# Performance work log

Hardware: AMD Instinct MI355X
Metric: run time of the kernel (lower is better)

## Reference

```python
"""Hybrid autoregressive decoder trunk: DEPTH pre-norm residual layers. Each layer has a
parallel gated token-mixer block (dilated sliding-window attention | RWKV-7 time mixing |
S5 complex-diagonal SSM + GLU) fed by one combined input projection. The branches are
projected to D_MODEL, merged by per-channel sigmoid gates and passed through one output
projection. A SwiGLU FFN follows, and a final RMSNorm closes the trunk. All mixers are causal.

Inputs: x (BATCH, SEQ, D_MODEL) float32; per-layer parameters stacked on a leading DEPTH axis.
Output: (BATCH, SEQ, D_MODEL).
"""
import math
import jax
import jax.numpy as jnp
from jax import lax

D_MODEL = 1024
BATCH = 8
SEQ = 4096
DEPTH = 2

HEAD_DIM = 64
ATTN_WIDTH = 3 * D_MODEL // 8
ATTN_HEADS = ATTN_WIDTH // HEAD_DIM
ATTN_GROUPS = ((128, 1), (512, 4), (2048, 16))
ATTN_HEADS_PER_GROUP = ATTN_HEADS // len(ATTN_GROUPS)
RWKV_WIDTH = 3 * D_MODEL // 8
RWKV_HEADS = RWKV_WIDTH // HEAD_DIM
DECAY_LORA = 64
AAA_LORA = 64
GATE_LORA = 128
RWKV_IN = 3 * RWKV_WIDTH + DECAY_LORA + AAA_LORA + GATE_LORA
RWKV_SPLITS = (RWKV_WIDTH, 2 * RWKV_WIDTH, 3 * RWKV_WIDTH,
               3 * RWKV_WIDTH + DECAY_LORA, 3 * RWKV_WIDTH + DECAY_LORA + AAA_LORA)
GN_EPS = 64e-5
SSM_WIDTH = D_MODEL // 4
SSM_GROUP_CH = 16
SSM_GROUPS = SSM_WIDTH // SSM_GROUP_CH
SSM_STATE = 64
STEP_MIN = 1e-3
STEP_MAX = 1e-1
N_BRANCH = 3
ATTN_IN = 3 * ATTN_WIDTH
RWKV_OFF = ATTN_IN
SSM_OFF = RWKV_OFF + RWKV_IN
GATE_OFF = SSM_OFF + SSM_WIDTH
N_IN = GATE_OFF + N_BRANCH * D_MODEL
FFN_HIDDEN = ((8 * D_MODEL + 3 * 256 - 1) // (3 * 256)) * 256
NORM_EPS = 1e-6


def rmsnorm(z, gain):
    zf = z.astype(jnp.float32)
    y = zf * lax.rsqrt(jnp.mean(zf * zf, axis=-1, keepdims=True) + NORM_EPS) * gain.astype(jnp.float32)
    return y.astype(z.dtype)


def token_shift(z):
    return jnp.pad(z, ((0, 0), (1, 0), (0, 0)))[:, :-1]


def dilated_window_attention(q, k, v, window, dilation):
    """Causal dilated window: query t attends t - j*dilation, j = 0..window//dilation.
    q, k, v: (B, S, H, E). Returns output (B, S, H, E) and log softmax denominator (B, S, H)."""
    bsz, s, h, e = q.shape
    n_back = window // dilation
    span = n_back * dilation
    s_pad = -(-s // span) * span
    nb = s_pad // span

    def blocks(z):
        z = jnp.pad(z, ((0, 0), (0, s_pad - s), (0, 0), (0, 0)))
        return z.reshape(bsz, nb, n_back, dilation, h, e)

    def with_prev(z):
        prev = jnp.pad(z, ((0, 0), (1, 0), (0, 0), (0, 0), (0, 0), (0, 0)))[:, :-1]
        return jnp.concatenate([prev, z], axis=2)

    qb = blocks(q).astype(jnp.float32)
    kb = with_prev(blocks(k)).astype(jnp.float32)
    vb = with_prev(blocks(v)).astype(jnp.float32)
    scores = jnp.einsum('bnqrhe,bnkrhe->bnrhqk', qb, kb) * (e ** -0.5)
    qi = jnp.arange(n_back)[:, None]
    kj = jnp.arange(2 * n_back)[None, :]
    band = (kj >= qi) & (kj <= qi + n_back)
    has_prev = (jnp.arange(nb) > 0)[:, None, None] | (jnp.arange(2 * n_back) >= n_back)[None, None, :]
    mask = band[None] & has_prev
    scores = jnp.where(mask[None, :, None, None], scores, -jnp.inf)
    mx = jnp.max(scores, axis=-1, keepdims=True)
    p = jnp.exp(scores - mx)
    den = jnp.sum(p, axis=-1, keepdims=True)
    out = jnp.einsum('bnrhqk,bnkrhe->bnqrhe', p / den, vb)
    lse = (mx + jnp.log(den))[..., 0]
    out = out.reshape(bsz, s_pad, h, e)[:, :s]
    lse = jnp.transpose(lse, (0, 1, 4, 2, 3)).reshape(bsz, s_pad, h)[:, :s]
    return out, lse


def dilated_mixture_attention(p_attn):
    """p_attn: (B, S, 3*ATTN_WIDTH) -> (B, S, ATTN_WIDTH). Group outputs weighted by
    their softmax denominators (normalised over groups per position and head slot)."""
    bsz, s, _ = p_attn.shape
    q, k, v = (t.reshape(bsz, s, ATTN_HEADS, HEAD_DIM) for t in jnp.split(p_attn, 3, axis=-1))
    outs, lses = [], []
    for g, (window, dilation) in enumerate(ATTN_GROUPS):
        hs = slice(g * ATTN_HEADS_PER_GROUP, (g + 1) * ATTN_HEADS_PER_GROUP)
        o, lse = dilated_window_attention(q[:, :, hs], k[:, :, hs], v[:, :, hs], window, dilation)
        outs.append(o)
        lses.append(lse)
    alpha = jax.nn.softmax(jnp.stack(lses, axis=0), axis=0)
    o = jnp.concatenate([o_g * alpha[g][..., None] for g, o_g in enumerate(outs)], axis=2)
    return o.reshape(bsz, s, ATTN_WIDTH)


def wkv7_scan(r, w, k, v, a, b):
    """RWKV-7 state recurrence per head, S (value x key):
    S_t = S_{t-1} diag(w_t) + (S_{t-1} a_t) b_t^T + v_t k_t^T,  y_t = S_t r_t.
    All inputs (B, S, H, E) float32; returns (B, S, H, E)."""
    bsz, _, h, e = r.shape

    def step(state, inp):
        r_t, w_t, k_t, v_t, a_t, b_t = inp
        sa = jnp.einsum('bhij,bhj->bhi', state, a_t)
        state = (state * w_t[:, :, None, :] + sa[..., None] * b_t[:, :, None, :]
                 + v_t[..., None] * k_t[:, :, None, :])
        return state, jnp.einsum('bhij,bhj->bhi', state, r_t)

    xs = tuple(jnp.moveaxis(t, 1, 0) for t in (r, w, k, v, a, b))
    _, y = lax.scan(step, jnp.zeros((bsz, h, e, e), jnp.float32), xs)
    return jnp.moveaxis(y, 0, 1)


def rwkv7_time_mix(p_rwkv, shift_mix, w0, w2, a0, a2, g2, k_k, k_a, r_k, ln_w, ln_b):
    """p_rwkv: (B, S, RWKV_IN) = [r | k | v | decay-lora-down | iclr-lora-down | gate-lora-down].
    Returns (B, S, RWKV_WIDTH)."""
    bsz, s, _ = p_rwkv.shape
    z = p_rwkv.astype(jnp.float32)
    z = z + (token_shift(z) - z) * shift_mix
    r, k, v, xw, xa, xg = jnp.split(z, RWKV_SPLITS, axis=-1)
    w = -jax.nn.softplus(-(w0 + jnp.tanh(xw) @ w2)) - 0.5
    decay = jnp.exp(-jnp.exp(w))
    a = jax.nn.sigmoid(a0 + xa @ a2)
    g = jax.nn.sigmoid(xg) @ g2

    def heads(t):
        return t.reshape(bsz, s, RWKV_HEADS, HEAD_DIM)

    kk = heads(k * k_k)
    kk = kk / jnp.maximum(jnp.linalg.norm(kk, axis=-1, keepdims=True), 1e-12)
    k = k * (1.0 + (a - 1.0) * k_a)
    r_h, k_h, v_h, a_h = heads(r), heads(k), heads(v), heads(a)
    y = wkv7_scan(r_h, heads(decay), k_h, v_h, -kk, kk * a_h)
    mu = jnp.mean(y, axis=-1, keepdims=True)
    var = jnp.mean(jnp.square(y - mu), axis=-1, keepdims=True)
    y = ((y - mu) * lax.rsqrt(var + GN_EPS)).reshape(bsz, s, RWKV_WIDTH) * ln_w + ln_b
    bonus = jnp.sum(r_h * k_h * r_k, axis=-1, keepdims=True) * v_h
    return (y + bonus.reshape(bsz, s, RWKV_WIDTH)) * g


def _complex_linear_combine(e1, e2):
    a1r, a1i, b1r, b1i = e1
    a2r, a2i, b2r, b2i = e2
    return (a2r * a1r - a2i * a1i, a2r * a1i + a2i * a1r,
            a2r * b1r - a2i * b1i + b2r, a2r * b1i + a2i * b1r + b2i)


def s5_glu(p_ssm, a_re, a_im, log_step, b_re, b_im, c_re, c_im, d_skip, w_val, w_gate):
    """p_ssm: (B, S, SSM_WIDTH), channels in groups of 16; each group drives one 64-dim
    complex-diagonal state (MIMO). ZOH discretisation, associative scan, y = Re(C x) + D u,
    then GELU and GLU. Returns (B, S, SSM_WIDTH)."""
    bsz, s, _ = p_ssm.shape
    u = p_ssm.astype(jnp.float32).reshape(bsz, s, SSM_GROUPS, SSM_GROUP_CH)
    lam_re = a_re.astype(jnp.float32)
    lam_im = a_im.astype(jnp.float32)
    step = jnp.exp(log_step.astype(jnp.float32))[:, None]
    mag = jnp.exp(lam_re * step)
    ang = lam_im * step
    abar_re, abar_im = mag * jnp.cos(ang), mag * jnp.sin(ang)
    inv = 1.0 / (lam_re * lam_re + lam_im * lam_im)
    f_re = ((abar_re - 1.0) * lam_re + abar_im * lam_im) * inv
    f_im = (abar_im * lam_re - (abar_re - 1.0) * lam_im) * inv
    bbar_re = f_re[..., None] * b_re - f_im[..., None] * b_im
    bbar_im = f_re[..., None] * b_im + f_im[..., None] * b_re
    bu_re = jnp.einsum('bsgc,gpc->bsgp', u, bbar_re)
    bu_im = jnp.einsum('bsgc,gpc->bsgp', u, bbar_im)
    shape = bu_re.shape
    _, _, x_re, x_im = lax.associative_scan(
        _complex_linear_combine,
        (jnp.broadcast_to(abar_re, shape), jnp.broadcast_to(abar_im, shape), bu_re, bu_im),
        axis=1)
    y = (jnp.einsum('bsgp,gcp->bsgc', x_re, c_re) - jnp.einsum('bsgp,gcp->bsgc', x_im, c_im)
         + d_skip.reshape(SSM_GROUPS, SSM_GROUP_CH) * u)
    zg = jax.nn.gelu(y.reshape(bsz, s, SSM_WIDTH))
    return (zg @ w_val) * jax.nn.sigmoid(zg @ w_gate)


def swiglu(u, w_gate_up, w_down):
    a, b = jnp.split(u @ w_gate_up, 2, axis=-1)
    return (jax.nn.silu(a) * b) @ w_down


def setup_inputs(seed: int = 0) -> dict:
    key = jax.random.key(seed)
    ks = iter(jax.random.split(key, 40))
    f32 = jnp.float32

    def nrm(shape, scale):
        return jax.random.normal(next(ks), shape, f32) * scale

    def uni(shape, lo, hi):
        return jax.random.uniform(next(ks), shape, f32, lo, hi)

    L, D = DEPTH, D_MODEL
    G, P, C = SSM_GROUPS, SSM_STATE, SSM_GROUP_CH
    return {
        "x": nrm((BATCH, SEQ, D), 1.0),
        "norm_mix": 1.0 + nrm((L, D), 0.02),
        "w_in": nrm((L, D, N_IN), D ** -0.5),
        "rwkv_shift_mix": uni((L, RWKV_IN), 0.0, 1.0),
        "rwkv_w0": uni((L, RWKV_WIDTH), -6.0, -1.0),
        "rwkv_w2": nrm((L, DECAY_LORA, RWKV_WIDTH), 0.1 * DECAY_LORA ** -0.5),
        "rwkv_a0": nrm((L, RWKV_WIDTH), 0.1),
        "rwkv_a2": nrm((L, AAA_LORA, RWKV_WIDTH), 0.5 * AAA_LORA ** -0.5),
        "rwkv_g2": nrm((L, GATE_LORA, RWKV_WIDTH), GATE_LORA ** -0.5),
        "rwkv_k_k": 0.85 + nrm((L, RWKV_WIDTH), 0.02),
        "rwkv_k_a": 1.0 + nrm((L, RWKV_WIDTH), 0.02),
        "rwkv_r_k": nrm((L, RWKV_HEADS, HEAD_DIM), 0.1),
        "rwkv_ln_w": 1.0 + nrm((L, RWKV_WIDTH), 0.02),
        "rwkv_ln_b": nrm((L, RWKV_WIDTH), 0.02),
        "ssm_a_re": -0.5 + nrm((L, G, P), 0.01),
        "ssm_a_im": jnp.pi * jnp.arange(P, dtype=f32) + nrm((L, G, P), 0.01),
        "ssm_log_step": uni((L, G), math.log(STEP_MIN), math.log(STEP_MAX)),
        "ssm_b_re": nrm((L, G, P, C), (2 * C) ** -0.5),
        "ssm_b_im": nrm((L, G, P, C), (2 * C) ** -0.5),
        "ssm_c_re": nrm((L, G, C, P), P ** -0.5),
        "ssm_c_im": nrm((L, G, C, P), P ** -0.5),
        "ssm_d": nrm((L, SSM_WIDTH), 1.0),
        "ssm_glu_val": nrm((L, SSM_WIDTH, SSM_WIDTH), SSM_WIDTH ** -0.5),
        "ssm_glu_gate": nrm((L, SSM_WIDTH, SSM_WIDTH), SSM_WIDTH ** -0.5),
        "w_branch_attn": nrm((L, ATTN_WIDTH, D), ATTN_WIDTH ** -0.5),
        "w_branch_rwkv": nrm((L, RWKV_WIDTH, D), RWKV_WIDTH ** -0.5),
        "w_branch_ssm": nrm((L, SSM_WIDTH, D), SSM_WIDTH ** -0.5),
        "w_out": nrm((L, D, D), D ** -0.5),
        "norm_ffn": 1.0 + nrm((L, D), 0.02),
        "ffn_w_gate_up": nrm((L, D, 2 * FFN_HIDDEN), D ** -0.5),
        "ffn_w_down": nrm((L, FFN_HIDDEN, D), FFN_HIDDEN ** -0.5),
        "norm_final": 1.0 + nrm((D,), 0.02),
    }


def reference(x, norm_mix, w_in, rwkv_shift_mix, rwkv_w0, rwkv_w2, rwkv_a0, rwkv_a2, rwkv_g2,
              rwkv_k_k, rwkv_k_a, rwkv_r_k, rwkv_ln_w, rwkv_ln_b, ssm_a_re, ssm_a_im, ssm_log_step,
              ssm_b_re, ssm_b_im, ssm_c_re, ssm_c_im, ssm_d, ssm_glu_val, ssm_glu_gate,
              w_branch_attn, w_branch_rwkv, w_branch_ssm, w_out, norm_ffn, ffn_w_gate_up,
              ffn_w_down, norm_final):
    h = x
    for l in range(DEPTH):
        u = rmsnorm(h, norm_mix[l])
        p = u @ w_in[l]
        bsz, s, _ = p.shape
        y_attn = dilated_mixture_attention(p[..., :ATTN_IN]) @ w_branch_attn[l]
        y_rwkv = rwkv7_time_mix(p[..., RWKV_OFF:SSM_OFF], rwkv_shift_mix[l], rwkv_w0[l], rwkv_w2[l],
                                rwkv_a0[l], rwkv_a2[l], rwkv_g2[l], rwkv_k_k[l], rwkv_k_a[l],
                                rwkv_r_k[l], rwkv_ln_w[l], rwkv_ln_b[l]) @ w_branch_rwkv[l]
        y_ssm = s5_glu(p[..., SSM_OFF:GATE_OFF], ssm_a_re[l], ssm_a_im[l], ssm_log_step[l],
                       ssm_b_re[l], ssm_b_im[l], ssm_c_re[l], ssm_c_im[l], ssm_d[l],
                       ssm_glu_val[l], ssm_glu_gate[l]) @ w_branch_ssm[l]
        gates = jax.nn.sigmoid(p[..., GATE_OFF:].astype(jnp.float32)).reshape(bsz, s, N_BRANCH, D_MODEL)
        merged = gates[:, :, 0] * y_attn + gates[:, :, 1] * y_rwkv + gates[:, :, 2] * y_ssm
        h = h + (merged @ w_out[l]).astype(h.dtype)
        u = rmsnorm(h, norm_ffn[l])
        h = h + swiglu(u, ffn_w_gate_up[l], ffn_w_down[l]).astype(h.dtype)
    return rmsnorm(h, norm_final)
```

## Files before the change

kernel.hip:

```cpp
#include <hip/hip_runtime.h>
#include <hip/hip_cooperative_groups.h>
#include <cstdio>
#include <cstdint>
namespace cg = cooperative_groups;
#ifndef ONE_LAUNCH
#define ONE_LAUNCH 1
#endif
namespace pg8 {
#define PG8_LAS __attribute__((address_space(3)))
typedef unsigned short bf16_t;
typedef short bf16x8 __attribute__((ext_vector_type(8)));
typedef float f32x4 __attribute__((ext_vector_type(4)));
typedef float f32x2 __attribute__((ext_vector_type(2)));
typedef unsigned u32x4 __attribute__((ext_vector_type(4)));
typedef unsigned u32x2 __attribute__((ext_vector_type(2)));
constexpr int BM = 256, BK = 64, HALF = 128, HTB = HALF * BK * 2  , STAGE_BYTES = 8 * HTB, NXCD = 8, WGM = 8;

__host__ __device__ __forceinline__ int lds_byte(int r, int c) { const int st = (r >> 4) * 2 + (c >> 5), rr = r & 15, cc = c & 31, ob = rr * 64 + cc * 2; return st * 1024 + (ob ^ (((ob >> 9) & 1) << 5)); }
__host__ __device__ __forceinline__ void stage_rc(int b, int& R, int& C) { const int st = b / 1024, sb = b % 1024, swz = sb ^ (((sb >> 9) & 1) << 5); R = (st >> 1) * 16 + swz / 64; C = (st & 1) * 32 + (swz % 64) / 2; }
__host__ __device__ __forceinline__ int perm32(int rho) { const int n = rho >> 4, i = rho & 15; return 8 * (i >> 2) + 4 * n + (i & 3); }

struct Unit { int pm, pn; };
constexpr size_t EP_XN = 68ull << 20, EP_PS = 132ull << 20, EP_GT = 308ull << 20, EP_SO = 404ull << 20, EP_BR = 421ull << 20;
struct Gemm { const bf16_t* A; const bf16_t* Bt; int N, K, lda; };

struct StaticOrder {
    static constexpr int nM = 128;
    int nN, G, c;
    __host__ __device__ void init(int N, int G_, int c_) { nN = N / BM; G = G_; c = c_; }
    __host__ __device__ bool next(int i, Unit& u) const {
        const int nwg = nM * nN;
        const long L = (long)i * G + c; if (L >= nwg) return false;
        int wgid = (int)L; { const int q = nwg / NXCD, r = nwg % NXCD, xcd = wgid % NXCD, off = wgid / NXCD; wgid = (xcd < r ? xcd * (q + 1) : r * (q + 1) + (xcd - r) * q) + off; }
        const int nig = WGM * nN, gid = wgid / nig, fm = gid * WGM, gsz = (nM - fm) < WGM ? (nM - fm) : WGM;
        u.pm = fm + ((wgid % nig) % gsz); u.pn = (wgid % nig) / gsz; return true;
    }
    __device__ __forceinline__ void a_ready(const Unit&) const {}
    __device__ __forceinline__ void done(const Unit&) const {}
};

__device__ __forceinline__ unsigned cvt_pk_bf16(float lo, float hi) { unsigned r; asm volatile("v_cvt_pk_bf16_f32 %0, %1, %2" : "=v"(r) : "v"(lo), "v"(hi)); return r; }
__device__ __forceinline__ float bf_lo(unsigned w) { return __uint_as_float(w << 16); }
__device__ __forceinline__ float bf_hi(unsigned w) { return __uint_as_float(w & 0xffff0000u); }
__device__ __forceinline__ float sigmoidf_(float x) { return __builtin_amdgcn_rcpf(1.0f + __expf(-x)); }


struct EpiAny;
__device__ __forceinline__ void epi_win(bf16_t* PS, unsigned char* GT, bf16_t* BRW, const f32x4 (&acc)[2][2][4][2], const Unit& u, int wr, int wc, int fr, int fq) {
        const int row0 = u.pm * BM + wr * 64 + fr;
        if (u.pn < 11) {
            const int col0 = u.pn * BM + wc * 32 + 8 * fq;
#pragma unroll
            for (int ai = 0; ai < 2; ++ai)
#pragma unroll
                for (int m = 0; m < 4; ++m) { bf16_t* rowp = PS + (size_t)(row0 + ai * HALF + m * 16) * 2816 + col0;
#pragma unroll
                    for (int bj = 0; bj < 2; ++bj) { const f32x4 v0 = acc[ai][bj][m][0], v1 = acc[ai][bj][m][1];
                        u32x4 w; w.x = cvt_pk_bf16(v0[0], v0[1]); w.y = cvt_pk_bf16(v0[2], v0[3]); w.z = cvt_pk_bf16(v1[0], v1[1]); w.w = cvt_pk_bf16(v1[2], v1[3]);
                        *(u32x4*)(rowp + bj * HALF) = w;
                        if (m == 3 && fr == 15) *(u32x4*)(BRW + (size_t)((row0 + ai * HALF + m * 16) >> 6) * 2816 + col0 + bj * HALF) = w; } }
        } else {
            const int col0 = (u.pn - 11) * BM + wc * 32 + 8 * fq;
#pragma unroll
            for (int ai = 0; ai < 2; ++ai)
#pragma unroll
                for (int m = 0; m < 4; ++m) { unsigned char* rowp = GT + (size_t)(row0 + ai * HALF + m * 16) * 3072 + col0;
#pragma unroll
                    for (int bj = 0; bj < 2; ++bj) { const f32x4 v0 = acc[ai][bj][m][0], v1 = acc[ai][bj][m][1];
                        unsigned q[8];
#pragma unroll
                        for (int k = 0; k < 4; ++k) { q[k] = (unsigned)(sigmoidf_(v0[k]) * 255.0f + 0.5f); q[4 + k] = (unsigned)(sigmoidf_(v1[k]) * 255.0f + 0.5f); }
                        u32x2 w; w.x = q[0] | (q[1] << 8) | (q[2] << 16) | (q[3] << 24); w.y = q[4] | (q[5] << 8) | (q[6] << 16) | (q[7] << 24);
                        *(u32x2*)(rowp + bj * HALF) = w; } }
        }
    }

__device__ __forceinline__ void epi_merge(bf16_t* MG, const unsigned char* GT, int gi, const f32x4 (&acc)[2][2][4][2], const Unit& u, int wr, int wc, int fr, int fq) {
        const int row0 = u.pm * BM + wr * 64 + fr, col0 = u.pn * BM + wc * 32 + 8 * fq;
#pragma unroll
        for (int ai = 0; ai < 2; ++ai)
#pragma unroll
            for (int m = 0; m < 4; ++m) { const size_t r = (size_t)(row0 + ai * HALF + m * 16);
#pragma unroll
                for (int bj = 0; bj < 2; ++bj) { const int c = col0 + bj * HALF;
                    const u32x2 gq = *(const u32x2*)(GT + r * 3072 + gi * 1024 + c);
                    float v[8];
#pragma unroll
                    for (int k = 0; k < 4; ++k) { v[k] = acc[ai][bj][m][0][k] * ((float)((gq.x >> (8 * k)) & 255u) * (1.0f / 255.0f)); v[4 + k] = acc[ai][bj][m][1][k] * ((float)((gq.y >> (8 * k)) & 255u) * (1.0f / 255.0f)); }
                    u32x4* dst = (u32x4*)(MG + r * 1024 + c);
                    if (gi > 0) { const u32x4 p = *dst;
                        v[0] += bf_lo(p.x); v[1] += bf_hi(p.x); v[2] += bf_lo(p.y); v[3] += bf_hi(p.y); v[4] += bf_lo(p.z); v[5] += bf_hi(p.z); v[6] += bf_lo(p.w); v[7] += bf_hi(p.w); }
                    u32x4 w; w.x = cvt_pk_bf16(v[0], v[1]); w.y = cvt_pk_bf16(v[2], v[3]); w.z = cvt_pk_bf16(v[4], v[5]); w.w = cvt_pk_bf16(v[6], v[7]);
                    *dst = w; } }
    }

__device__ __forceinline__ void epi_res(const float* base, float* out, const f32x4 (&acc)[2][2][4][2], const Unit& u, int wr, int wc, int fr, int fq) {
        const int row0 = u.pm * BM + wr * 64 + fr, col0 = u.pn * BM + wc * 32 + 4 * fq;
#pragma unroll
        for (int ai = 0; ai < 2; ++ai)
#pragma unroll
            for (int m = 0; m < 4; ++m) { const size_t off = (size_t)(row0 + ai * HALF + m * 16) * 1024 + col0;
#pragma unroll
                for (int bj = 0; bj < 2; ++bj)
#pragma unroll
                    for (int n = 0; n < 2; ++n) { const f32x4 b = *(const f32x4*)(base + off + bj * HALF + n * 16); *(f32x4*)(out + off + bj * HALF + n * 16) = b + acc[ai][bj][m][n]; } }
    }

template <int MODE> __device__ __forceinline__ void epi_pair(bf16_t* O, int ldo, const f32x4 (&acc)[2][2][4][2], const Unit& u, int wr, int wc, int fr, int fq) {
        const int row0 = u.pm * BM + wr * 64 + fr, col0 = u.pn * HALF + wc * 32 + 8 * fq;
#pragma unroll
        for (int ai = 0; ai < 2; ++ai)
#pragma unroll
            for (int m = 0; m < 4; ++m) { bf16_t* rowp = O + (size_t)(row0 + ai * HALF + m * 16) * ldo + col0;
                float v[8];
#pragma unroll
                for (int n = 0; n < 2; ++n)
#pragma unroll
                    for (int k = 0; k < 4; ++k) { const float a = acc[ai][0][m][n][k], b = acc[ai][1][m][n][k];
                        v[4 * n + k] = (MODE == 0) ? (a * sigmoidf_(a) * b) : (a * sigmoidf_(b)); }
                u32x4 w; w.x = cvt_pk_bf16(v[0], v[1]); w.y = cvt_pk_bf16(v[2], v[3]); w.z = cvt_pk_bf16(v[4], v[5]); w.w = cvt_pk_bf16(v[6], v[7]);
                *(u32x4*)rowp = w; }
    }


struct EpiAny {
    int kind;
    int gi; unsigned char* ws; const float* base; float* out;
    __device__ __forceinline__ bool perm() const { return kind != 2; }
    __device__ __forceinline__ void operator()(const f32x4 (&acc)[2][2][4][2], const Unit& u, int wr, int wc, int fr, int fq) const {
        if (kind == 0) epi_win((bf16_t*)(ws + EP_PS), ws + EP_GT, (bf16_t*)(ws + EP_BR), acc, u, wr, wc, fr, fq);
        else if (kind == 1) epi_merge((bf16_t*)(ws + EP_XN), ws + EP_GT, gi, acc, u, wr, wc, fr, fq);
        else if (kind == 2) epi_res(base, out, acc, u, wr, wc, fr, fq);
        else if (kind == 3) epi_pair<0>((bf16_t*)(ws + EP_PS), 2816, acc, u, wr, wc, fr, fq);
        else epi_pair<1>((bf16_t*)(ws + EP_SO), 256, acc, u, wr, wc, fr, fq);
    }
};

template <class Epi, class Sched, bool ALIGN_EPI = false>
__device__ __forceinline__ void gemm_phase(PG8_LAS unsigned char* lds, const Gemm g, const Sched& S, const Epi& E) {
    int tid_ = threadIdx.x; asm volatile("" : "+v"(tid_));
    const int tid = tid_, wid = __builtin_amdgcn_readfirstlane(tid >> 6), lane = tid & 63, wr = wid >> 2, wc = wid & 3, fr = lane & 15, fq = lane >> 4;
    const int K = g.K, lda = g.lda, nt = K / BK;
    unsigned voffA[2], voffB[2];
#pragma unroll
    for (int i = 0; i < 2; ++i) { int R, C; stage_rc(tid * 16 + i * 8192, R, C); const int Rb = E.perm() ? ((R & ~31) + perm32(R & 31)) : R;
        voffA[i] = (unsigned)(R * lda + C) * 2u; voffB[i] = (unsigned)(Rb * K + C) * 2u; }
    const size_t kstep = (size_t)(BK * 2);
    const size_t hstepA = (size_t)HALF * lda * 2, hstepB = (size_t)HALF * K * 2;
    const size_t tstepA = 2 * hstepA, tstepB = 2 * hstepB;
    const unsigned ldsw = (unsigned)wid * 1024u;
    const int aoff = lds_byte(wr * 64 + fr, fq * 8), boff = lds_byte(wc * 32 + fr, fq * 8);
#define PG8_SA(b, h) (((b) * 2 + (h)) * HTB)
#define PG8_SB(b, h) ((4 + (b) * 2 + (h)) * HTB)
#define PG8_STAGE(bufoff, gbase, voff) do { _Pragma("unroll") for (int _i = 0; _i < 2; ++_i) \
        __builtin_amdgcn_global_load_lds((const unsigned*)((const char*)(gbase) + (voff)[_i]), (PG8_LAS unsigned*)(lds + (bufoff) + ldsw + _i * 8192), 16, 0, 0); } while (0)
#define PG8_LDA(dst, b, h) do { _Pragma("unroll") for (int m = 0; m < 4; ++m) _Pragma("unroll") for (int k = 0; k < 2; ++k) dst[m][k] = *(const PG8_LAS bf16x8*)(lds + PG8_SA(b, h) + aoff + m * 2048 + k * 1024); } while (0)
#define PG8_LDB(dst, b, h) do { _Pragma("unroll") for (int n = 0; n < 2; ++n) _Pragma("unroll") for (int k = 0; k < 2; ++k) dst[n][k] = *(const PG8_LAS bf16x8*)(lds + PG8_SB(b, h) + boff + n * 2048 + k * 1024); } while (0)
#define PG8_MMA(ai, bj, At, Bt) do { __builtin_amdgcn_s_setprio(1); _Pragma("unroll") for (int m = 0; m < 4; ++m) _Pragma("unroll") for (int n = 0; n < 2; ++n) _Pragma("unroll") for (int k = 0; k < 2; ++k) \
        acc[ai][bj][m][n] = __builtin_amdgcn_mfma_f32_16x16x32_bf16(Bt[n][k], At[m][k], acc[ai][bj][m][n], 0, 0, 0); __builtin_amdgcn_s_setprio(0); } while (0)
#define PG8_WAIT_V(n) asm volatile("s_waitcnt vmcnt(" #n ")" ::: "memory")
#define PG8_WAIT_L(n) asm volatile("s_waitcnt lgkmcnt(" #n ")" ::: "memory")
#define PG8_BAR __builtin_amdgcn_s_barrier()
#define PG8_SCHED __builtin_amdgcn_sched_barrier(0)
    Unit cur, nxt; int ui = 0;
    if (!S.next(0, cur)) return;
    f32x4 acc[2][2][4][2];
#pragma unroll
    for (int a = 0; a < 2; ++a)
#pragma unroll
        for (int b = 0; b < 2; ++b)
#pragma unroll
            for (int m = 0; m < 4; ++m)
#pragma unroll
                for (int n = 0; n < 2; ++n) acc[a][b][m][n] = (f32x4){0.f, 0.f, 0.f, 0.f};
    bf16x8 At[4][2], B0[2][2], B1[2][2];
    const char* cA = (const char*)g.A + (size_t)cur.pm * tstepA; const char* cB = (const char*)g.Bt + (size_t)cur.pn * tstepB;
    S.a_ready(cur);
    PG8_STAGE(PG8_SB(0, 0), cB, voffB); PG8_STAGE(PG8_SB(0, 1), cB + hstepB, voffB); PG8_STAGE(PG8_SA(0, 0), cA, voffA); PG8_STAGE(PG8_SA(0, 1), cA + hstepA, voffA);
    if (wr == 1) PG8_BAR;
    PG8_WAIT_V(2); PG8_BAR;
    PG8_STAGE(PG8_SB(1, 0), cB + kstep, voffB); PG8_STAGE(PG8_SA(1, 0), cA + kstep, voffA); PG8_STAGE(PG8_SB(1, 1), cB + hstepB + kstep, voffB);
    PG8_WAIT_V(6); PG8_BAR;
    for (;;) {
        const bool has_next = S.next(ui + 1, nxt);
        const char* nA = has_next ? (const char*)g.A + (size_t)nxt.pm * tstepA : cA; const char* nB = has_next ? (const char*)g.Bt + (size_t)nxt.pn * tstepB : cB;
        for (int t = 0; t < nt; t += 2) {
            const bool last = (t == nt - 2);
            const char* a1 = cA + (size_t)(t + 1) * kstep;
            const char* a2 = last ? nA : cA + (size_t)(t + 2) * kstep; const char* b2 = last ? nB : cB + (size_t)(t + 2) * kstep;
            const char* a3 = a2 + kstep; const char* b3 = b2 + kstep;
            if (last && has_next) S.a_ready(nxt);
            PG8_LDB(B0, 0, 0); PG8_LDB(B1, 0, 1); PG8_SCHED; PG8_LDA(At, 0, 0); PG8_STAGE(PG8_SA(1, 1), a1 + hstepA, voffA);
            PG8_WAIT_V(8); PG8_WAIT_L(0); PG8_BAR; PG8_MMA(0, 0, At, B0); PG8_MMA(0, 1, At, B1); PG8_BAR; PG8_SCHED;
            PG8_LDA(At, 0, 1); PG8_STAGE(PG8_SB(0, 0), b2, voffB); PG8_STAGE(PG8_SB(0, 1), b2 + hstepB, voffB); PG8_STAGE(PG8_SA(0, 0), a2, voffA);
            PG8_WAIT_V(8); PG8_WAIT_L(0); PG8_BAR; PG8_MMA(1, 0, At, B0); PG8_MMA(1, 1, At, B1); PG8_BAR; PG8_SCHED;
            PG8_LDB(B0, 1, 0); PG8_LDB(B1, 1, 1); PG8_SCHED; PG8_LDA(At, 1, 0); PG8_STAGE(PG8_SA(0, 1), a2 + hstepA, voffA);
            PG8_WAIT_V(8); PG8_WAIT_L(0); PG8_BAR; PG8_MMA(0, 0, At, B0); PG8_MMA(0, 1, At, B1); PG8_BAR; PG8_SCHED;
            PG8_LDA(At, 1, 1); PG8_STAGE(PG8_SB(1, 0), b3, voffB); PG8_STAGE(PG8_SB(1, 1), b3 + hstepB, voffB); PG8_STAGE(PG8_SA(1, 0), a3, voffA);
            PG8_WAIT_V(8); PG8_WAIT_L(0); PG8_BAR; PG8_MMA(1, 0, At, B0); PG8_MMA(1, 1, At, B1); PG8_BAR; PG8_SCHED;
        }
        if constexpr (ALIGN_EPI) { if (wr == 0) PG8_BAR; }
        E(acc, cur, wr, wc, fr, fq); S.done(cur);
        if (!has_next) break;
#pragma unroll
        for (int a = 0; a < 2; ++a)
#pragma unroll
            for (int b = 0; b < 2; ++b)
#pragma unroll
                for (int m = 0; m < 4; ++m)
#pragma unroll
                    for (int n = 0; n < 2; ++n) acc[a][b][m][n] = (f32x4){0.f, 0.f, 0.f, 0.f};
        cur = nxt; cA = nA; cB = nB; ++ui;
        if constexpr (ALIGN_EPI) { if (wr == 1) PG8_BAR; }
    }
    PG8_WAIT_V(0);
    if constexpr (!ALIGN_EPI) { if (wr == 0) PG8_BAR; }
    PG8_BAR;
#undef PG8_SA
#undef PG8_SB
#undef PG8_STAGE
#undef PG8_LDA
#undef PG8_LDB
#undef PG8_MMA
#undef PG8_WAIT_V
#undef PG8_WAIT_L
#undef PG8_BAR
#undef PG8_SCHED
}
}
constexpr int NWAVES = 8, NTHREADS = 512;
constexpr int BATCH = 8, SEQ = 4096, T = BATCH * SEQ, D = 1024, DEPTH = 2;
constexpr int NIN = 5888, PSW = 2816, NGATE = 3072, FFH = 2816;
constexpr int C_Q = 0, C_K = 384, C_V = 768, C_RW = 1152, C_LORA = 2304, C_SSM = 2560;
constexpr float NORM_EPS = 1e-6f, GN_EPS = 64e-5f;

constexpr size_t MiB = 1u << 20;
constexpr size_t WS_CTL = 0, CTL_ZERO_BYTES = 1 * MiB;
constexpr size_t WS_W = 1 * MiB, W_LAYER = 33 * MiB;
constexpr size_t WO_IN = 0, WO_BA = 12 * MiB, WO_BR = WO_BA + 768 * 1024, WO_BS = WO_BR + 768 * 1024, WO_OUT = 14 * MiB, WO_GU = 16 * MiB, WO_DN = 27 * MiB, WO_GLU = 32 * MiB + 512 * 1024,
                 WO_W2 = WO_GLU + 256 * 1024, WO_A2 = WO_W2 + 48 * 1024, WO_G2 = WO_A2 + 48 * 1024;
constexpr size_t WS_XN = 68 * MiB;
constexpr size_t WS_PS = 132 * MiB;
constexpr size_t WS_GT = 308 * MiB;
constexpr size_t WS_SO = 404 * MiB;
constexpr size_t WS_LSE = 420 * MiB;
constexpr size_t WS_SCR = 421 * MiB;
constexpr size_t WS_BR = WS_SCR;
constexpr size_t WS_RMC = WS_SCR + 3 * MiB;
constexpr size_t WS_RNT = WS_RMC + 24 * MiB;
constexpr size_t WS_REM = WS_RNT + 24 * MiB;
constexpr size_t WS_RGL = WS_REM + 24 * MiB;
static_assert(WS_RGL + 1 * MiB <= 512 * MiB, "scratch map");
constexpr size_t WS_END = 512 * MiB;

constexpr int LDS_BYTES = 147456;
constexpr int MISC_OFF = LDS_BYTES - 128;
constexpr int CW_BAR = 4096;

#define GAS __attribute__((address_space(1)))
#define LAS __attribute__((address_space(3)))
typedef unsigned short bf16;
typedef unsigned v4u __attribute__((ext_vector_type(4)));
typedef unsigned v2u __attribute__((ext_vector_type(2)));
typedef float f32x4 __attribute__((ext_vector_type(4)));
#define LDS_WAIT() asm volatile("s_waitcnt lgkmcnt(0)" ::: "memory")
#define VM_WAIT() asm volatile("s_waitcnt vmcnt(0)" ::: "memory")
__device__ __forceinline__ unsigned f2bf(float f) { unsigned u = __builtin_bit_cast(unsigned, f); return (u + 0x7fffu + ((u >> 16) & 1u)) >> 16; }
__device__ __forceinline__ unsigned pk2(float lo, float hi) { return f2bf(lo) | (f2bf(hi) << 16); }
__device__ __forceinline__ float bf2f(bf16 b) { return __uint_as_float((unsigned)b << 16); }
__device__ __forceinline__ float bflo(unsigned w) { return __uint_as_float(w << 16); }
__device__ __forceinline__ float bfhi(unsigned w) { return __uint_as_float(w & 0xffff0000u); }
template <int M> __device__ __forceinline__ float shx(float v) { static_assert(M < 32, "shx: xor mask inside a 32-lane half"); return __int_as_float(__builtin_amdgcn_ds_swizzle(__float_as_int(v), (M << 10) | 0x1f)); }
__device__ __forceinline__ float xsum32(float v) { auto r = __builtin_amdgcn_permlane32_swap(__float_as_uint(v), __float_as_uint(v), false, false); return __uint_as_float(r[0]) + __uint_as_float(r[1]); }
__device__ __forceinline__ float xmax32(float v) { auto r = __builtin_amdgcn_permlane32_swap(__float_as_uint(v), __float_as_uint(v), false, false); return fmaxf(__uint_as_float(r[0]), __uint_as_float(r[1])); }
__device__ __forceinline__ float wave_sum(float v) { v += shx<1>(v); v += shx<2>(v); v += shx<4>(v); v += shx<8>(v); v += shx<16>(v); return xsum32(v); }
__device__ __forceinline__ float sigm(float x) { return 1.0f / (1.0f + __expf(-x)); }

struct Args { const float* in[32]; float* out; unsigned char* ws; int ph_lo, ph_hi; };

typedef __attribute__((address_space(4))) const unsigned char* kptr_t;
struct KA {
    kptr_t p;
    typedef const float* cfptr_t; typedef float* fptr_t; typedef unsigned char* ucptr_t;
    __device__ __forceinline__ const float* in(int i) const { return *(const __attribute__((address_space(4))) cfptr_t*)(p + 8 * i); }
    __device__ __forceinline__ float* out() const { return *(const __attribute__((address_space(4))) fptr_t*)(p + 256); }
    __device__ __forceinline__ unsigned char* ws() const { return *(const __attribute__((address_space(4))) ucptr_t*)(p + 264); }
};
static_assert(sizeof(Args) == 280, "Args layout");

struct Ctx {
    unsigned char* lds; unsigned char* ws; float* out;
    int tid, lane, wave, G, bid;
};

__device__ __forceinline__ void tr_item(const float* W, int ldw, int K, int nblk, bf16* WT, int goff, float* scr, int item, int lane) {
    const int kb = item / nblk, nb = item % nblk, k0 = 64 * kb, n0 = 32 * nb;
#pragma unroll 8
    for (int i = 0; i < 32; ++i) { const int kk = 2 * i + (lane >> 5); scr[kk * 33 + (lane & 31)] = W[(size_t)(k0 + kk) * ldw + n0 + (lane & 31)]; }
    LDS_WAIT(); asm volatile("" ::: "memory");
    const int c = lane & 7;
#pragma unroll
    for (int j = 0; j < 4; ++j) { const int n = (lane >> 3) + 8 * j; const float* s = scr + (8 * c) * 33 + n;
        v4u o; o.x = pk2(s[0 * 33], s[1 * 33]); o.y = pk2(s[2 * 33], s[3 * 33]); o.z = pk2(s[4 * 33], s[5 * 33]); o.w = pk2(s[6 * 33], s[7 * 33]);
        const int nn = n0 + n; const int drow = goff < 0 ? nn : ((nn >> 7) * 256 + goff + (nn & 127));
        *(v4u*)(WT + (size_t)drow * K + k0 + 8 * c) = o; }
    LDS_WAIT(); asm volatile("" ::: "memory");
}

__device__ __forceinline__ void phase_prep(const KA& A, const Ctx& F) {
    float* scr = (float*)(F.lds + F.wave * 16384);
    const int gw = F.bid * NWAVES + F.wave, NGW = F.G * NWAVES;
    constexpr int NM = 13;
    constexpr int cnt[NM] = {16 * 184, 6 * 32, 6 * 32, 4 * 32, 16 * 32, 16 * 88, 16 * 88, 44 * 32, 4 * 8, 4 * 8, 12, 12, 24};
    constexpr int per_layer = cnt[0] + cnt[1] + cnt[2] + cnt[3] + cnt[4] + cnt[5] + cnt[6] + cnt[7] + cnt[8] + cnt[9] + cnt[10] + cnt[11] + cnt[12];
    for (int it = gw; it < DEPTH * per_layer; it += NGW) {
        const int l = it / per_layer; int r = it % per_layer;
        unsigned char* wl = F.ws + WS_W + (size_t)l * W_LAYER;
        if (r < cnt[0]) { tr_item(A.in(2) + (size_t)l * D * NIN, NIN, D, NIN / 32, (bf16*)(wl + WO_IN), -1, scr, r, F.lane); continue; } r -= cnt[0];
        if (r < cnt[1]) { tr_item(A.in(24) + (size_t)l * 384 * D, D, 384, D / 32, (bf16*)(wl + WO_BA), -1, scr, r, F.lane); continue; } r -= cnt[1];
        if (r < cnt[2]) { tr_item(A.in(25) + (size_t)l * 384 * D, D, 384, D / 32, (bf16*)(wl + WO_BR), -1, scr, r, F.lane); continue; } r -= cnt[2];
        if (r < cnt[3]) { tr_item(A.in(26) + (size_t)l * 256 * D, D, 256, D / 32, (bf16*)(wl + WO_BS), -1, scr, r, F.lane); continue; } r -= cnt[3];
        if (r < cnt[4]) { tr_item(A.in(27) + (size_t)l * D * D, D, D, D / 32, (bf16*)(wl + WO_OUT), -1, scr, r, F.lane); continue; } r -= cnt[4];
        if (r < cnt[5]) { tr_item(A.in(29) + (size_t)l * D * 2 * FFH, 2 * FFH, D, FFH / 32, (bf16*)(wl + WO_GU), 0, scr, r, F.lane); continue; } r -= cnt[5];
        if (r < cnt[6]) { tr_item(A.in(29) + (size_t)l * D * 2 * FFH + FFH, 2 * FFH, D, FFH / 32, (bf16*)(wl + WO_GU), 128, scr, r, F.lane); continue; } r -= cnt[6];
        if (r < cnt[7]) { tr_item(A.in(30) + (size_t)l * FFH * D, D, FFH, D / 32, (bf16*)(wl + WO_DN), -1, scr, r, F.lane); continue; } r -= cnt[7];
        if (r < cnt[8]) { tr_item(A.in(22) + (size_t)l * 256 * 256, 256, 256, 8, (bf16*)(wl + WO_GLU), 0, scr, r, F.lane); continue; } r -= cnt[8];
        if (r < cnt[9]) { tr_item(A.in(23) + (size_t)l * 256 * 256, 256, 256, 8, (bf16*)(wl + WO_GLU), 128, scr, r, F.lane); continue; } r -= cnt[9];
        if (r < cnt[10]) { tr_item(A.in(5) + (size_t)l * 64 * 384, 384, 64, 12, (bf16*)(wl + WO_W2), -1, scr, r, F.lane); continue; } r -= cnt[10];
        if (r < cnt[11]) { tr_item(A.in(7) + (size_t)l * 64 * 384, 384, 64, 12, (bf16*)(wl + WO_A2), -1, scr, r, F.lane); continue; } r -= cnt[11];
        tr_item(A.in(8) + (size_t)l * 128 * 384, 384, 128, 12, (bf16*)(wl + WO_G2), -1, scr, r, F.lane);
    }
}

template <bool OUT_F32> __device__ __forceinline__ void phase_rmsnorm(const KA& A, const Ctx& F, const float* src, const float* gain, void* dst) {
    const int gw = F.bid * NWAVES + F.wave, NGW = F.G * NWAVES;
    f32x4 gv[4];
#pragma unroll
    for (int j = 0; j < 4; ++j) gv[j] = *((const f32x4*)gain + F.lane + 64 * j);
    for (int m = gw; m < T; m += NGW) {
        const f32x4* xr = (const f32x4*)(src + (size_t)m * D) + F.lane;
        f32x4 v[4]; float s = 0.f;
#pragma unroll
        for (int j = 0; j < 4; ++j) { v[j] = xr[64 * j]; s += (v[j].x * v[j].x + v[j].y * v[j].y) + (v[j].z * v[j].z + v[j].w * v[j].w); }
        const float rs = 1.0f / sqrtf(wave_sum(s) * (1.0f / D) + NORM_EPS);
        if (OUT_F32) {
            f32x4* o = (f32x4*)((float*)dst + (size_t)m * D) + F.lane;
#pragma unroll
            for (int j = 0; j < 4; ++j) o[64 * j] = v[j] * rs * gv[j];
        } else {
            v2u* o = (v2u*)((bf16*)dst + (size_t)m * D) + F.lane;
#pragma unroll
            for (int j = 0; j < 4; ++j) { const f32x4 y = v[j] * rs * gv[j]; v2u w; w.x = pk2(y.x, y.y); w.y = pk2(y.z, y.w); o[64 * j] = w; }
        }
    }
}
__device__ __forceinline__ void attn_v1(const KA& A, const Ctx& F, int blk, int nblk) {
    bf16* PS = (bf16*)(F.ws + WS_PS); float* LSE = (float*)(F.ws + WS_LSE);
#pragma unroll 1
    for (int item = blk * NTHREADS + F.tid; item < T * 12; item += nblk * NTHREADS) {
        const int hf = item & 1, it2 = item >> 1;
        const int h = it2 / T, bt = it2 % T, t = bt % SEQ;
        const int g = h >> 1, dil = (g == 0) ? 1 : (g == 1 ? 4 : 16);
        unsigned qp_[16]; float o[32];
        { const v4u* qp = (const v4u*)(PS + (size_t)bt * PSW + C_Q + h * 64 + hf * 32);
#pragma unroll
          for (int c = 0; c < 4; ++c) { const v4u w = qp[c]; qp_[4 * c + 0] = w.x; qp_[4 * c + 1] = w.y; qp_[4 * c + 2] = w.z; qp_[4 * c + 3] = w.w; } }
#pragma unroll
        for (int c = 0; c < 32; ++c) o[c] = 0.f;
        float mx = -1e30f, l = 0.f;
#pragma unroll 1
        for (int j = 0; j <= 128; ++j) {
            const int tk = t - j * dil; if (tk < 0) break;
            const size_t rowk = (size_t)(bt - j * dil) * PSW;
            const v4u* kp = (const v4u*)(PS + rowk + C_K + h * 64 + hf * 32); const v4u* vp = (const v4u*)(PS + rowk + C_V + h * 64 + hf * 32);
            float s = 0.f;
#pragma unroll
            for (int c = 0; c < 4; ++c) { const v4u w = kp[c];
                s += bflo(qp_[4 * c + 0]) * bflo(w.x) + bfhi(qp_[4 * c + 0]) * bfhi(w.x) + bflo(qp_[4 * c + 1]) * bflo(w.y) + bfhi(qp_[4 * c + 1]) * bfhi(w.y)
                   + bflo(qp_[4 * c + 2]) * bflo(w.z) + bfhi(qp_[4 * c + 2]) * bfhi(w.z) + bflo(qp_[4 * c + 3]) * bflo(w.w) + bfhi(qp_[4 * c + 3]) * bfhi(w.w); }
            s += shx<1>(s);
            s *= 0.125f;
            const float mn = fmaxf(mx, s), cf = __expf(mx - mn), p = __expf(s - mn);
            l = l * cf + p; mx = mn;
#pragma unroll
            for (int c = 0; c < 4; ++c) { const v4u w = vp[c];
                o[8 * c + 0] = o[8 * c + 0] * cf + p * bflo(w.x); o[8 * c + 1] = o[8 * c + 1] * cf + p * bfhi(w.x); o[8 * c + 2] = o[8 * c + 2] * cf + p * bflo(w.y); o[8 * c + 3] = o[8 * c + 3] * cf + p * bfhi(w.y);
                o[8 * c + 4] = o[8 * c + 4] * cf + p * bflo(w.z); o[8 * c + 5] = o[8 * c + 5] * cf + p * bfhi(w.z); o[8 * c + 6] = o[8 * c + 6] * cf + p * bflo(w.w); o[8 * c + 7] = o[8 * c + 7] * cf + p * bfhi(w.w); }
        }
        const float il = 1.0f / l;
        v4u* op = (v4u*)(PS + (size_t)bt * PSW + C_Q + h * 64 + hf * 32);
#pragma unroll
        for (int c = 0; c < 4; ++c) { v4u w; w.x = pk2(o[8 * c + 0] * il, o[8 * c + 1] * il); w.y = pk2(o[8 * c + 2] * il, o[8 * c + 3] * il); w.z = pk2(o[8 * c + 4] * il, o[8 * c + 5] * il); w.w = pk2(o[8 * c + 6] * il, o[8 * c + 7] * il); op[c] = w; }
        if (hf == 0) LSE[(size_t)bt * 6 + h] = mx + __logf(l);
    }
}
__device__ __forceinline__ void attn_finalize(const KA& A, const Ctx& F) {
    bf16* PS = (bf16*)(F.ws + WS_PS); const float* LSE = (const float*)(F.ws + WS_LSE);
    for (int item = F.bid * NTHREADS + F.tid; item < T * 48; item += F.G * NTHREADS) {
        const int bt = item / 48, r = item % 48, h = r >> 3, c = r & 7, j = h & 1;
        const float l0 = LSE[(size_t)bt * 6 + j], l1 = LSE[(size_t)bt * 6 + 2 + j], l2 = LSE[(size_t)bt * 6 + 4 + j], lm = LSE[(size_t)bt * 6 + h];
        const float mx = fmaxf(l0, fmaxf(l1, l2));
        const float al = __expf(lm - mx) / (__expf(l0 - mx) + __expf(l1 - mx) + __expf(l2 - mx));
        v4u* p = (v4u*)(PS + (size_t)bt * PSW + C_Q + h * 64) + c; v4u w = *p;
        w.x = pk2(bflo(w.x) * al, bfhi(w.x) * al); w.y = pk2(bflo(w.y) * al, bfhi(w.y) * al); w.z = pk2(bflo(w.z) * al, bfhi(w.z) * al); w.w = pk2(bflo(w.w) * al, bfhi(w.w) * al);
        *p = w;
    }
}

__device__ __forceinline__ void rwkv_v1(const KA& A, const Ctx& F, int l, int b, int h) {
    constexpr int CH = 32;
    bf16* PS = (bf16*)(F.ws + WS_PS);
    float* L = (float*)F.lds;
    float* ZR = L, *ZK = L + CH * 64, *ZV = L + 2 * CH * 64, *ZX = L + 3 * CH * 64;
    float* WD = ZX + CH * 256, *KA = WD + CH * 64, *KB = KA + CH * 64, *GG = KB + CH * 64, *YB = GG + CH * 64, *BON = YB + CH * 64, *PREV = BON + 64;
    const float* mix = A.in(3) + (size_t)l * 1408;
    const float* w0 = A.in(4) + l * 384, *w2 = A.in(5) + (size_t)l * 64 * 384, *a0 = A.in(6) + l * 384, *a2 = A.in(7) + (size_t)l * 64 * 384, *g2 = A.in(8) + (size_t)l * 128 * 384;
    const float* k_k = A.in(9) + l * 384, *k_a = A.in(10) + l * 384, *r_k = A.in(11) + l * 384, *ln_w = A.in(12) + l * 384, *ln_b = A.in(13) + l * 384;
    const int tid = F.tid, lane = F.lane;
    const int hc = h * 64 + lane;
    float S[8];
#pragma unroll
    for (int j = 0; j < 8; ++j) S[j] = 0.f;
    const int si = tid >> 3, sj = (tid & 7) * 8;
#pragma unroll 1
    for (int ch = 0; ch < SEQ / CH; ++ch) {
        const int t0 = ch * CH; const size_t row0 = (size_t)b * SEQ + t0;
        float* PRc = PREV + (ch & 1) * 192, *PRn = PREV + ((ch + 1) & 1) * 192;
#pragma unroll 1
        for (int e = tid; e < CH * 192; e += NTHREADS) {
            const int t = e / 192, c3 = e % 192, which = c3 >> 6, c = c3 & 63;
            const int col = C_RW + which * 384 + h * 64 + c;
            const float cur = bf2f(PS[(row0 + t) * PSW + col]);
            float prev;
            if (t == 0) prev = (ch == 0) ? 0.f : PRc[c3]; else prev = bf2f(PS[(row0 + t - 1) * PSW + col]);
            if (t == CH - 1) PRn[c3] = cur;
            const float z = cur + (prev - cur) * mix[which * 384 + h * 64 + c];
            L[which * CH * 64 + t * 64 + c] = z;
        }
#pragma unroll 1
        for (int e = tid; e < CH * 256; e += NTHREADS) {
            const int t = e >> 8, j = e & 255; const int col = C_LORA + j;
            const float cur = bf2f(PS[(row0 + t) * PSW + col]);
            const float prev = (t0 + t == 0) ? 0.f : bf2f(PS[(row0 + t - 1) * PSW + col]);
            float z = cur + (prev - cur) * mix[1152 + j];
            if (j < 64) z = tanhf(z); else if (j >= 128) z = sigm(z);
            ZX[t * 256 + j] = z;
        }
        __syncthreads();
        {
            float accw[4], acca[4], accg[4];
#pragma unroll
            for (int i = 0; i < 4; ++i) { accw[i] = 0.f; acca[i] = 0.f; accg[i] = 0.f; }
#pragma unroll 2
            for (int j = 0; j < 64; ++j) { const float ww = w2[j * 384 + hc], aa = a2[j * 384 + hc];
#pragma unroll
                for (int i = 0; i < 4; ++i) { const int t = F.wave + 8 * i; accw[i] += ZX[t * 256 + j] * ww; acca[i] += ZX[t * 256 + 64 + j] * aa; } }
#pragma unroll 2
            for (int j = 0; j < 128; ++j) { const float gg = g2[j * 384 + hc];
#pragma unroll
                for (int i = 0; i < 4; ++i) { const int t = F.wave + 8 * i; accg[i] += ZX[t * 256 + 128 + j] * gg; } }
            const float w0c = w0[hc], a0c = a0[hc], kkc = k_k[hc], kac = k_a[hc], rkc = r_k[hc];
#pragma unroll
            for (int i = 0; i < 4; ++i) { const int t = F.wave + 8 * i; const int o = t * 64 + lane;
                const float x = -(w0c + accw[i]); const float sp = (x > 20.f) ? x : log1pf(__expf(x)); const float w = -sp - 0.5f;
                const float av = sigm(a0c + acca[i]);
                const float kraw = ZK[o]; float kk = kraw * kkc; const float nrm = sqrtf(wave_sum(kk * kk)); kk = kk / fmaxf(nrm, 1e-12f);
                const float knew = kraw * (1.0f + (av - 1.0f) * kac);
                const float bon = wave_sum(ZR[o] * knew * rkc);
                ZK[o] = knew; WD[o] = __expf(-__expf(w)); KA[o] = -kk; KB[o] = kk * av; GG[o] = accg[i]; if (lane == 0) BON[t] = bon; }
        }
        __syncthreads();
#pragma unroll 2
        for (int t = 0; t < CH; ++t) {
            const f32x4 a0v = *(const f32x4*)(KA + t * 64 + sj), a1v = *(const f32x4*)(KA + t * 64 + sj + 4);
            const f32x4 w0v = *(const f32x4*)(WD + t * 64 + sj), w1v = *(const f32x4*)(WD + t * 64 + sj + 4);
            const f32x4 b0v = *(const f32x4*)(KB + t * 64 + sj), b1v = *(const f32x4*)(KB + t * 64 + sj + 4);
            const f32x4 k0v = *(const f32x4*)(ZK + t * 64 + sj), k1v = *(const f32x4*)(ZK + t * 64 + sj + 4);
            const f32x4 r0v = *(const f32x4*)(ZR + t * 64 + sj), r1v = *(const f32x4*)(ZR + t * 64 + sj + 4);
            const float vi = ZV[t * 64 + si];
            float sa = 0.f;
#pragma unroll
            for (int j = 0; j < 4; ++j) sa += S[j] * a0v[j] + S[4 + j] * a1v[j];
            sa += shx<1>(sa); sa += shx<2>(sa); sa += shx<4>(sa);
            float y = 0.f;
#pragma unroll
            for (int j = 0; j < 4; ++j) { S[j] = S[j] * w0v[j] + sa * b0v[j] + vi * k0v[j]; S[4 + j] = S[4 + j] * w1v[j] + sa * b1v[j] + vi * k1v[j]; y += S[j] * r0v[j] + S[4 + j] * r1v[j]; }
            y += shx<1>(y); y += shx<2>(y); y += shx<4>(y);
            if ((tid & 7) == 0) YB[t * 64 + si] = y;
        }
        __syncthreads();
        const float lw = ln_w[hc], lb = ln_b[hc];
#pragma unroll
        for (int i = 0; i < 4; ++i) { const int t = F.wave + 8 * i; const int o = t * 64 + lane;
            const float y = YB[o]; const float mu = wave_sum(y) * (1.0f / 64.0f); const float dv = y - mu; const float var = wave_sum(dv * dv) * (1.0f / 64.0f);
            const float yn = dv * (1.0f / sqrtf(var + GN_EPS)) * lw + lb;
            const float out = (yn + BON[t] * ZV[o]) * GG[o];
            PS[(row0 + t) * PSW + C_RW + h * 64 + lane] = (bf16)f2bf(out); }
        __syncthreads();
    }
}

__device__ __forceinline__ float gelu_tanh(float x) { const float u = 0.7978845608028654f * (x + 0.044715f * x * x * x); return 0.5f * x * (1.0f + tanhf(u)); }
__device__ __forceinline__ void ssm_v1(const KA& A, const Ctx& F, int l, int b, int g) {
    bf16* PS = (bf16*)(F.ws + WS_PS);
    float* L = (float*)F.lds;
    float* U = L, *XR = L + 1024, *XI = L + 1024 + 64 * 65, *CR = L + 1024 + 2 * 64 * 65, *CI = CR + 1024;
    const int tid = F.tid, lane = F.lane, p = lane;
    float are, aim, bre[16], bim[16];
    {
        const float step = __expf(A.in(16)[l * 16 + g]);
        const float lr = A.in(14)[(size_t)l * 1024 + g * 64 + p], li = A.in(15)[(size_t)l * 1024 + g * 64 + p];
        const float mag = __expf(lr * step), ang = li * step; float sn, cs; sincosf(ang, &sn, &cs);
        are = mag * cs; aim = mag * sn;
        const float inv = 1.0f / (lr * lr + li * li);
        const float fre = ((are - 1.0f) * lr + aim * li) * inv, fim = (aim * lr - (are - 1.0f) * li) * inv;
        const float* br = A.in(17) + (size_t)l * 16384 + (size_t)(g * 64 + p) * 16, *bi = A.in(18) + (size_t)l * 16384 + (size_t)(g * 64 + p) * 16;
#pragma unroll
        for (int c = 0; c < 16; ++c) { bre[c] = fre * br[c] - fim * bi[c]; bim[c] = fre * bi[c] + fim * br[c]; }
    }
    for (int e = tid; e < 1024; e += NTHREADS) { CR[e] = A.in(19)[(size_t)l * 16384 + g * 1024 + e]; CI[e] = A.in(20)[(size_t)l * 16384 + g * 1024 + e]; }
    const float* dsk = A.in(21) + l * 256 + g * 16;
    float xr = 0.f, xi = 0.f;
#pragma unroll 1
    for (int ch = 0; ch < SEQ / 64; ++ch) {
        const size_t row0 = (size_t)b * SEQ + ch * 64;
        for (int e = tid; e < 1024; e += NTHREADS) { const int t = e >> 4, c = e & 15; U[e] = bf2f(PS[(row0 + t) * PSW + C_SSM + g * 16 + c]); }
        __syncthreads();
#pragma unroll
        for (int i = 0; i < 8; ++i) { const int t = F.wave + 8 * i; float sr = 0.f, sii = 0.f;
#pragma unroll
            for (int c = 0; c < 16; ++c) { const float u = U[t * 16 + c]; sr += bre[c] * u; sii += bim[c] * u; }
            XR[t * 65 + p] = sr; XI[t * 65 + p] = sii; }
        __syncthreads();
        if (F.wave == 0) {
#pragma unroll 4
            for (int t = 0; t < 64; ++t) { const float nr = are * xr - aim * xi + XR[t * 65 + p], ni = are * xi + aim * xr + XI[t * 65 + p]; xr = nr; xi = ni; XR[t * 65 + p] = xr; XI[t * 65 + p] = xi; }
        }
        __syncthreads();
        { const int t = tid >> 3, c2 = (tid & 7) * 2;
#pragma unroll
          for (int q = 0; q < 2; ++q) { const int c = c2 + q; float y = 0.f;
#pragma unroll 4
              for (int pp = 0; pp < 64; ++pp) y += CR[c * 64 + pp] * XR[t * 65 + pp] - CI[c * 64 + pp] * XI[t * 65 + pp];
              y += dsk[c] * U[t * 16 + c];
              PS[(row0 + t) * PSW + C_SSM + g * 16 + c] = (bf16)f2bf(gelu_tanh(y)); } }
        __syncthreads();
    }
}
typedef short bf16x8_t __attribute__((ext_vector_type(8)));
typedef float f32x16 __attribute__((ext_vector_type(16)));
typedef short v4i16_t __attribute__((ext_vector_type(4)));
typedef __bf16 bf16x2_t __attribute__((ext_vector_type(2)));
typedef float f32x2_t __attribute__((ext_vector_type(2)));
__device__ __forceinline__ unsigned cvtpk(float lo, float hi) { f32x2_t v = {lo, hi}; bf16x2_t b = __builtin_convertvector(v, bf16x2_t); return __builtin_bit_cast(unsigned, b); }
__device__ __forceinline__ v4i16_t ds_tr16(const unsigned char* p) { return __builtin_amdgcn_ds_read_tr16_b64_v4i16((LAS v4i16_t*)p); }
__device__ __forceinline__ int crow16(int g, int hh) { return (g & 3) + 8 * (g >> 2) + 4 * hh; }

constexpr int ATT_VS = 96;
constexpr int ATT_ITEMS = BATCH * 6 * 16;

__device__ __forceinline__ void attn_v2(const KA& A, const Ctx& F, int blk, int nblk) {
    bf16* PS = (bf16*)(F.ws + WS_PS); float* LSE = (float*)(F.ws + WS_LSE);
    unsigned char* VI = F.lds;
    const int lane = F.lane, q = lane & 31, hh = lane >> 5, w = F.wave;
#pragma unroll 1
    for (int item = blk; item < ATT_ITEMS; item += nblk) {
        const int idx16 = item & 15, h = (item >> 4) % 6, b = item / 96;
        const int g = h >> 1, dsh = 2 * g, dil = 1 << dsh;
        const int bpr = 16 >> dsh, r = idx16 / bpr, i0 = (idx16 % bpr) * 256;
        const size_t tb = (size_t)b * SEQ + r;
#pragma unroll
        for (int ps = 0; ps < 6; ++ps) { const int row = (F.tid >> 3) + 64 * ps, ch = F.tid & 7; int ki = i0 - 128 + row; ki = ki < 0 ? 0 : ki;
            const v4u v = *(const v4u*)(PS + (tb + (size_t)ki * dil) * PSW + C_V + h * 64 + ch * 8);
            *(v4u*)(VI + (row * ATT_VS + ch * 8) * 2) = v; }
        bf16x8_t qf[4];
        { const bf16* qp = PS + (tb + (size_t)(i0 + 32 * w + q) * dil) * PSW + C_Q + h * 64 + 8 * hh;
#pragma unroll
          for (int s = 0; s < 4; ++s) qf[s] = *(const bf16x8_t*)(qp + 16 * s); }
        f32x16 p[5];
#pragma unroll
        for (int kt = 0; kt < 5; ++kt) {
            int ki = i0 + 32 * w - 128 + 32 * kt + q; ki = ki < 0 ? 0 : ki;
            const bf16* kp = PS + (tb + (size_t)ki * dil) * PSW + C_K + h * 64 + 8 * hh;
            bf16x8_t kf[4];
#pragma unroll
            for (int s = 0; s < 4; ++s) kf[s] = *(const bf16x8_t*)(kp + 16 * s);
            f32x16 acc = {};
#pragma unroll
            for (int s = 0; s < 4; ++s) acc = __builtin_amdgcn_mfma_f32_32x32x16_bf16(kf[s], qf[s], acc, 0, 0, 0);
            p[kt] = acc;
        }
        const int kbase = i0 + 32 * w - 128;
        float mx = -3.0e38f;
#pragma unroll
        for (int kt = 0; kt < 5; ++kt)
#pragma unroll
            for (int gq = 0; gq < 16; ++gq) { const int kl = crow16(gq, hh); const int dist = q + 128 - 32 * kt - kl;
                const bool ok = (dist >= 0) && (dist <= 128) && (kbase + 32 * kt + kl >= 0);
                const float s = ok ? p[kt][gq] : -3.0e38f; p[kt][gq] = s; mx = fmaxf(mx, s); }
        mx = xmax32(mx);
        const float sc = 0.125f * 1.4426950408889634f;
        float l = 0.f;
#pragma unroll
        for (int kt = 0; kt < 5; ++kt)
#pragma unroll
            for (int gq = 0; gq < 16; ++gq) { const float e = __builtin_amdgcn_exp2f((p[kt][gq] - mx) * sc); p[kt][gq] = e; l += e; }
        l = xsum32(l);
        __syncthreads();
        f32x16 o[2]; o[0] = f32x16{}; o[1] = f32x16{};
        const unsigned char* vb = VI + ((32 * w + 4 * hh + ((lane & 15) >> 2)) * ATT_VS + 16 * ((lane >> 4) & 1) + 4 * (lane & 3)) * 2;
#pragma unroll
        for (int kt = 0; kt < 5; ++kt)
#pragma unroll
            for (int s = 0; s < 2; ++s) {
                v4u pw; pw.x = cvtpk(p[kt][8 * s + 0], p[kt][8 * s + 1]); pw.y = cvtpk(p[kt][8 * s + 2], p[kt][8 * s + 3]); pw.z = cvtpk(p[kt][8 * s + 4], p[kt][8 * s + 5]); pw.w = cvtpk(p[kt][8 * s + 6], p[kt][8 * s + 7]);
                const bf16x8_t pb = __builtin_bit_cast(bf16x8_t, pw);
#pragma unroll
                for (int dt = 0; dt < 2; ++dt) {
                    const unsigned char* vp = vb + ((32 * kt + 16 * s) * ATT_VS + 32 * dt) * 2;
                    const v4i16_t lo = ds_tr16(vp), hi = ds_tr16(vp + 8 * ATT_VS * 2);
                    const bf16x8_t va = (bf16x8_t){lo[0], lo[1], lo[2], lo[3], hi[0], hi[1], hi[2], hi[3]};
                    o[dt] = __builtin_amdgcn_mfma_f32_32x32x16_bf16(va, pb, o[dt], 0, 0, 0);
                }
            }
        const float il = 1.0f / l;
        bf16* op = PS + (tb + (size_t)(i0 + 32 * w + q) * dil) * PSW + C_Q + h * 64 + 4 * hh;
#pragma unroll
        for (int dt = 0; dt < 2; ++dt)
#pragma unroll
            for (int g4 = 0; g4 < 4; ++g4) { v2u wv; wv.x = cvtpk(o[dt][4 * g4 + 0] * il, o[dt][4 * g4 + 1] * il); wv.y = cvtpk(o[dt][4 * g4 + 2] * il, o[dt][4 * g4 + 3] * il);
                *(v2u*)(op + 32 * dt + 8 * g4) = wv; }
        if (hh == 0) LSE[(tb + (size_t)(i0 + 32 * w + q) * dil) * 6 + h] = mx * 0.125f + __logf(l);
        __syncthreads();
    }
}
constexpr int TS = 72;
constexpr int RL_A = 0, RL_B = 9216, RL_K = 18432, RL_R = 27648, RL_AT = 36864, RL_VT = 46080, RL_BHT = 55296, RL_KHT = 64512,
              RL_AAK = 73728, RL_ARB = 82944, RL_ARK = 92160, RL_AABF = 101376, RL_TF = 117760, RL_PB = 134144;
constexpr int RL_TB = RL_A, RL_XT = RL_B, RL_WT = RL_K, RL_UT = RL_AAK;
constexpr int RL_WLF = 73728, RL_ALF = 90112, RL_GF = 106496, RL_LW = 122880;
static_assert(RL_LW + 16384 <= LDS_BYTES && RL_PB + 3072 <= LDS_BYTES, "rwkv LDS map");
constexpr int RW_ITEMS = BATCH * 6 * 64;
#ifndef SEC
#define SEC 0xFFFF
#endif

__device__ __forceinline__ bf16x8_t ldfrag(const unsigned char* tile, int row, int s, int hh) { return *(const bf16x8_t*)(tile + (row * TS + 16 * s + 8 * hh) * 2); }
__device__ __forceinline__ f32x16 mm64(f32x16 acc, const unsigned char* At, int arow0, const unsigned char* Bt, int brow0, int ks, int lane) {
    const int r = lane & 31, hh = lane >> 5;
#pragma unroll
    for (int s = 0; s < 4; ++s) if (s < ks) acc = __builtin_amdgcn_mfma_f32_32x32x16_bf16(ldfrag(At, arow0 + r, s, hh), ldfrag(Bt, brow0 + r, s, hh), acc, 0, 0, 0);
    return acc;
}
__device__ __forceinline__ void st_tileT(unsigned char* tile, int ncol, int m0, const f32x16& acc, int hh) {
#pragma unroll
    for (int g4 = 0; g4 < 4; ++g4) { v2u wv; wv.x = cvtpk(acc[4 * g4 + 0], acc[4 * g4 + 1]); wv.y = cvtpk(acc[4 * g4 + 2], acc[4 * g4 + 3]);
        *(v2u*)(tile + (ncol * TS + m0 + 8 * g4 + 4 * hh) * 2) = wv; }
}
__device__ __forceinline__ bf16x8_t pack8(const float (&z)[8]) { v4u pw; pw.x = cvtpk(z[0], z[1]); pw.y = cvtpk(z[2], z[3]); pw.z = cvtpk(z[4], z[5]); pw.w = cvtpk(z[6], z[7]); return __builtin_bit_cast(bf16x8_t, pw); }
__device__ __forceinline__ void unpack8(const v4u w, float (&z)[8]) { z[0] = bflo(w.x); z[1] = bfhi(w.x); z[2] = bflo(w.y); z[3] = bfhi(w.y); z[4] = bflo(w.z); z[5] = bfhi(w.z); z[6] = bflo(w.w); z[7] = bfhi(w.w); }

template <int ACT> __device__ __forceinline__ bf16x8_t lora_frag(const bf16* PS, size_t grow, bool first, int jcol, const float* mix) {
    float c[8], p[8];
    unpack8(*(const v4u*)(PS + grow * PSW + C_LORA + jcol), c);
    if (first) {
#pragma unroll
        for (int e = 0; e < 8; ++e) p[e] = 0.f;
    } else unpack8(*(const v4u*)(PS + (grow - 1) * PSW + C_LORA + jcol), p);
    const f32x4 m0 = *(const f32x4*)(mix + 1152 + jcol), m1 = *(const f32x4*)(mix + 1152 + jcol + 4);
    float z[8];
#pragma unroll
    for (int e = 0; e < 8; ++e) { const float mm = e < 4 ? m0[e] : m1[e - 4]; float v = c[e] + (p[e] - c[e]) * mm;
        if (ACT == 1) v = 1.0f - 2.0f / (__expf(2.0f * v) + 1.0f); else if (ACT == 2) v = sigm(v);
        z[e] = v; }
    return pack8(z);
}

__device__ __forceinline__ void rwkv_p1(const KA& A, const Ctx& F, int l) {
    bf16* PS = (bf16*)(F.ws + WS_PS); const bf16* BRB = (const bf16*)(F.ws + WS_BR);
    unsigned char* L = F.lds;
    unsigned char* wl = F.ws + WS_W + (size_t)l * W_LAYER;
    const bf16* W2T = (const bf16*)(wl + WO_W2); const bf16* A2T = (const bf16*)(wl + WO_A2); const bf16* G2T = (const bf16*)(wl + WO_G2);
    const float* mix = A.in(3) + (size_t)l * 1408;
    int tid = F.tid, lane = F.lane, r32 = lane & 31, hh = lane >> 5; const int w = F.wave;
#define RW_FENCE() do { __syncthreads(); asm volatile("" : "+v"(tid)); lane = tid & 63; r32 = lane & 31; hh = lane >> 5; hc = h * 64 + lane; } while (0)
#pragma unroll 1
    for (int item = F.bid; item < RW_ITEMS; item += F.G) {
        const int j = item & 63, h = (item >> 6) % 6, b = item / 384;
        const size_t row0 = (size_t)b * SEQ + 64 * j;
        int hc = h * 64 + lane;
        if (SEC & 1) {
            const int tl = (w & 3), ct = tl >> 1, tt = tl & 1;
            const size_t grow = row0 + 32 * tt + r32; const bool first = (j == 0) && (tt == 0) && (r32 == 0);
            if (w < 4) {
                f32x16 acc = {};
#pragma unroll
                for (int s = 0; s < 8; ++s) { const bf16x8_t af = *(const bf16x8_t*)(G2T + (size_t)(h * 64 + 32 * ct + r32) * 128 + 16 * s + 8 * hh);
                    acc = __builtin_amdgcn_mfma_f32_32x32x16_bf16(af, lora_frag<2>(PS, grow, first, 128 + 16 * s + 8 * hh, mix), acc, 0, 0, 0); }
                float* G = (float*)(L + RL_GF);
#pragma unroll
                for (int g4 = 0; g4 < 4; ++g4) *(f32x4*)(G + (32 * tt + r32) * 64 + 32 * ct + 8 * g4 + 4 * hh) = (f32x4){acc[4 * g4], acc[4 * g4 + 1], acc[4 * g4 + 2], acc[4 * g4 + 3]};
            } else {
                f32x16 accw = {}, acca = {};
#pragma unroll
                for (int s = 0; s < 4; ++s) {
                    const bf16x8_t wf = *(const bf16x8_t*)(W2T + (size_t)(h * 64 + 32 * ct + r32) * 64 + 16 * s + 8 * hh);
                    const bf16x8_t af = *(const bf16x8_t*)(A2T + (size_t)(h * 64 + 32 * ct + r32) * 64 + 16 * s + 8 * hh);
                    accw = __builtin_amdgcn_mfma_f32_32x32x16_bf16(wf, lora_frag<1>(PS, grow, first, 16 * s + 8 * hh, mix), accw, 0, 0, 0);
                    acca = __builtin_amdgcn_mfma_f32_32x32x16_bf16(af, lora_frag<0>(PS, grow, first, 64 + 16 * s + 8 * hh, mix), acca, 0, 0, 0); }
                float* WLp = (float*)(L + RL_WLF); float* ALp = (float*)(L + RL_ALF);
#pragma unroll
                for (int g4 = 0; g4 < 4; ++g4) { const int o = (32 * tt + r32) * 64 + 32 * ct + 8 * g4 + 4 * hh;
                    *(f32x4*)(WLp + o) = (f32x4){accw[4 * g4], accw[4 * g4 + 1], accw[4 * g4 + 2], accw[4 * g4 + 3]};
                    *(f32x4*)(ALp + o) = (f32x4){acca[4 * g4], acca[4 * g4 + 1], acca[4 * g4 + 2], acca[4 * g4 + 3]}; }
            }
        }
        float rr[8], kn[8], vv[8], kk[8], bb[8], eadd[8];
        {
            const float mr = mix[hc], mk = mix[384 + hc], mv = mix[768 + hc];
#pragma unroll
            for (int i = 0; i < 8; ++i) { const int t = w + 8 * i; const size_t g = row0 + t;
                const bf16* cp = PS + g * PSW + C_RW + hc;
                const float cr = bf2f(cp[0]), ck = bf2f(cp[384]), cv = bf2f(cp[768]);
                float pr, pk, pv;
                if (t == 0) { if (j == 0) { pr = 0.f; pk = 0.f; pv = 0.f; } else { const bf16* bp = BRB + (size_t)(b * 64 + j - 1) * PSW + C_RW + hc; pr = bf2f(bp[0]); pk = bf2f(bp[384]); pv = bf2f(bp[768]); } }
                else { const bf16* pp = cp - PSW; pr = bf2f(pp[0]); pk = bf2f(pp[384]); pv = bf2f(pp[768]); }
                rr[i] = cr + (pr - cr) * mr; kn[i] = ck + (pk - ck) * mk; vv[i] = cv + (pv - cv) * mv; }
        }
        RW_FENCE();
        if (SEC & 2) {
            const float* WLp = (const float*)(L + RL_WLF); const float* ALp = (const float*)(L + RL_ALF); const float* G = (const float*)(L + RL_GF); float* LW = (float*)(L + RL_LW);
            const float w0c = A.in(4)[l * 384 + hc], a0c = A.in(6)[l * 384 + hc], kkc = A.in(9)[l * 384 + hc], kac = A.in(10)[l * 384 + hc], rkc = A.in(11)[l * 384 + hc];
            const float lnw = A.in(12)[l * 384 + hc], lnb = A.in(13)[l * 384 + hc];
            bf16* EM = (bf16*)(F.ws + WS_REM) + (size_t)item * 4096;
#pragma unroll
            for (int i = 0; i < 8; ++i) { const int t = w + 8 * i; const int o = t * 64 + lane;
                const float x = -(w0c + WLp[o]); const float sp = (x > 20.f) ? x : log1pf(__expf(x)); const float wv = -sp - 0.5f;
                LW[o] = -__expf(wv);
                const float av = sigm(a0c + ALp[o]); const float gv = G[o];
                float kq = kn[i] * kkc; const float nrm = sqrtf(wave_sum(kq * kq)); kq = kq / fmaxf(nrm, 1e-12f);
                const float knew = kn[i] * (1.0f + (av - 1.0f) * kac);
                const float bon = wave_sum(rr[i] * knew * rkc);
                kk[i] = kq; bb[i] = kq * av; kn[i] = knew;
                EM[o] = (bf16)f2bf(lnw * gv); eadd[i] = (lnb + bon * vv[i]) * gv; }
        }
        RW_FENCE();
        if ((SEC & 4) && w == 0) { float* LW = (float*)(L + RL_LW); float c[64];
#pragma unroll
            for (int t = 0; t < 64; ++t) c[t] = LW[t * 64 + lane];
#pragma unroll
            for (int t = 1; t < 64; ++t) c[t] += c[t - 1];
#pragma unroll
            for (int t = 0; t < 64; ++t) LW[t * 64 + lane] = c[t];
            ((float*)(F.ws + WS_RGL))[(size_t)item * 64 + lane] = __expf(c[63]); }
        RW_FENCE();
        if (SEC & 8) {
            const float* CU = (const float*)(L + RL_LW); const float cl = CU[63 * 64 + lane];
            bf16* At = (bf16*)(L + RL_A), *Bt = (bf16*)(L + RL_B), *Kt = (bf16*)(L + RL_K), *Rt = (bf16*)(L + RL_R);
            bf16* ATt = (bf16*)(L + RL_AT), *VTt = (bf16*)(L + RL_VT), *BHt = (bf16*)(L + RL_BHT), *KHt = (bf16*)(L + RL_KHT);
#pragma unroll
            for (int i = 0; i < 8; ++i) { const int t = w + 8 * i;
                const float ct = CU[t * 64 + lane], cp = (t == 0) ? 0.f : CU[(t - 1) * 64 + lane];
                const float ep = __expf(cp), et = __expf(ct), ei = __expf(-ct), eh = __expf(cl - ct);
                const bf16 av = (bf16)f2bf(-kk[i] * ep);
                At[t * TS + lane] = av; ATt[lane * TS + t] = av;
                Rt[t * TS + lane] = (bf16)f2bf(rr[i] * et);
                Bt[t * TS + lane] = (bf16)f2bf(bb[i] * ei); Kt[t * TS + lane] = (bf16)f2bf(kn[i] * ei);
                VTt[lane * TS + t] = (bf16)f2bf(vv[i]); BHt[lane * TS + t] = (bf16)f2bf(bb[i] * eh); KHt[lane * TS + t] = (bf16)f2bf(kn[i] * eh); }
        }
        RW_FENCE();
#pragma unroll
        for (int rep = 0; rep < ((SEC & 16) ? 2 : 0); ++rep) { const int job = w + 8 * rep, prod = job >> 2, tt = (job >> 1) & 1, st = job & 1;
            f32x16 acc = {};
            acc = mm64(acc, L + ((prod & 1) ? RL_K : RL_B), 32 * st, L + ((prod & 2) ? RL_R : RL_A), 32 * tt, 4, lane);
            const int t = 32 * tt + r32; const int incl = prod >> 1;
#pragma unroll
            for (int g = 0; g < 16; ++g) { const int s = 32 * st + crow16(g, hh); if (!(s < t + incl)) acc[g] = 0.f; }
            if (prod == 0) { float* AF = (float*)(L + RL_AABF);
#pragma unroll
                for (int g4 = 0; g4 < 4; ++g4) *(f32x4*)(AF + t * 64 + 32 * st + 8 * g4 + 4 * hh) = (f32x4){acc[4 * g4], acc[4 * g4 + 1], acc[4 * g4 + 2], acc[4 * g4 + 3]};
            } else st_tileT(L + (prod == 1 ? RL_AAK : (prod == 2 ? RL_ARB : RL_ARK)), t, 32 * st, acc, hh);
        }
        RW_FENCE();
        if (SEC & 32) {
            const float* AF = (const float*)(L + RL_AABF); float* TF = (float*)(L + RL_TF); float* PB = (float*)(L + RL_PB);
            if (w == 0) {
                const int I = lane >> 4, jc = lane & 15; float x[16];
#pragma unroll
                for (int r = 0; r < 16; ++r) { float s = (r == jc) ? 1.f : 0.f;
#pragma unroll
                    for (int q = 0; q < 16; ++q) if (q < r) s += AF[(16 * I + r) * 64 + 16 * I + q] * x[q];
                    x[r] = s; TF[(16 * I + r) * 64 + 16 * I + jc] = s; }
            } else if (w >= 4) { const int tl = w - 4, tt = tl >> 1, it = tl & 1;
                f32x16 acc = {};
                acc = mm64(acc, L + RL_AAK, 32 * tt, L + RL_VT, 32 * it, tt ? 4 : 2, lane);
                st_tileT(L + RL_XT, 32 * it + r32, 32 * tt, acc, hh); }
            RW_FENCE();
#pragma unroll 1
            for (int dist = 1; dist < 4; ++dist) { const int nb = 4 - dist;
                for (int o = tid; o < nb * 256; o += NTHREADS) { const int J = o >> 8, I = J + dist, rw = (o >> 4) & 15, cc = o & 15; float s = 0.f;
                    for (int Kb = J; Kb < I; ++Kb)
#pragma unroll
                        for (int m = 0; m < 16; ++m) s += AF[(16 * I + rw) * 64 + 16 * Kb + m] * TF[(16 * Kb + m) * 64 + 16 * J + cc];
                    PB[o] = s; }
                __syncthreads();
                for (int o = tid; o < nb * 256; o += NTHREADS) { const int J = o >> 8, I = J + dist, rw = (o >> 4) & 15, cc = o & 15; float s = 0.f;
#pragma unroll
                    for (int m = 0; m < 16; ++m) s += TF[(16 * I + rw) * 64 + 16 * I + m] * PB[(J << 8) + m * 16 + cc];
                    TF[(16 * I + rw) * 64 + 16 * J + cc] = s; }
                __syncthreads();
            }
            bf16* TB = (bf16*)(L + RL_TB);
#pragma unroll
            for (int e = 0; e < 8; ++e) { const int o = tid + NTHREADS * e, t = o >> 6, s = o & 63; TB[t * TS + s] = ((s >> 4) > (t >> 4)) ? (bf16)0 : (bf16)f2bf(TF[o]); }
        }
        RW_FENCE();
        if (SEC & 64) { const int mat = w >> 2, tl = w & 3, tt = tl >> 1, nt = tl & 1;
          f32x16 acc = {};
          acc = mm64(acc, L + RL_TB, 32 * tt, L + (mat ? RL_XT : RL_AT), 32 * nt, tt ? 4 : 2, lane);
          st_tileT(L + (mat ? RL_UT : RL_WT), 32 * nt + r32, 32 * tt, acc, hh); }
        RW_FENCE();
        if (SEC & 128) { const int tl = w & 3, ta = tl >> 1, tb2 = tl & 1;
          if (w < 4) {
              f32x16 acc = {};
              acc = mm64(acc, L + RL_WT, 32 * ta, L + RL_BHT, 32 * tb2, 4, lane);
              bf16* MC = (bf16*)(F.ws + WS_RMC) + (size_t)item * 4096;
#pragma unroll
              for (int g4 = 0; g4 < 4; ++g4) { v2u wv; wv.x = cvtpk(acc[4 * g4], acc[4 * g4 + 1]); wv.y = cvtpk(acc[4 * g4 + 2], acc[4 * g4 + 3]); *(v2u*)(MC + (32 * tb2 + r32) * 64 + 32 * ta + 8 * g4 + 4 * hh) = wv; }
              f32x16 an = {};
              an = mm64(an, L + RL_BHT, 32 * ta, L + RL_UT, 32 * tb2, 4, lane);
              an = mm64(an, L + RL_KHT, 32 * ta, L + RL_VT, 32 * tb2, 4, lane);
              bf16* NT = (bf16*)(F.ws + WS_RNT) + (size_t)item * 4096;
#pragma unroll
              for (int g4 = 0; g4 < 4; ++g4) { v2u wv; wv.x = cvtpk(an[4 * g4], an[4 * g4 + 1]); wv.y = cvtpk(an[4 * g4 + 2], an[4 * g4 + 3]); *(v2u*)(NT + (32 * tb2 + r32) * 64 + 32 * ta + 8 * g4 + 4 * hh) = wv; }
          } else {
              f32x16 acc = {};
              acc = mm64(acc, L + RL_WT, 32 * ta, L + RL_ARB, 32 * tb2, tb2 ? 4 : 2, lane);
              const int t = 32 * tb2 + r32; const bf16* Rt = (const bf16*)(L + RL_R);
              bf16* qd = PS + (row0 + t) * PSW + C_RW + h * 64;
#pragma unroll
              for (int g4 = 0; g4 < 4; ++g4) { const int c0 = 32 * ta + 8 * g4 + 4 * hh; const v2u rv = *(const v2u*)(Rt + t * TS + c0);
                  v2u wv; wv.x = cvtpk(acc[4 * g4] + bflo(rv.x), acc[4 * g4 + 1] + bfhi(rv.x)); wv.y = cvtpk(acc[4 * g4 + 2] + bflo(rv.y), acc[4 * g4 + 3] + bfhi(rv.y)); *(v2u*)(qd + c0) = wv; }
              f32x16 ay = {};
              ay = mm64(ay, L + RL_UT, 32 * ta, L + RL_ARB, 32 * tb2, tb2 ? 4 : 2, lane);
              ay = mm64(ay, L + RL_VT, 32 * ta, L + RL_ARK, 32 * tb2, tb2 ? 4 : 2, lane);
              bf16* yd = PS + (row0 + t) * PSW + C_RW + 384 + h * 64;
#pragma unroll
              for (int g4 = 0; g4 < 4; ++g4) { v2u wv; wv.x = cvtpk(ay[4 * g4], ay[4 * g4 + 1]); wv.y = cvtpk(ay[4 * g4 + 2], ay[4 * g4 + 3]); *(v2u*)(yd + 32 * ta + 8 * g4 + 4 * hh) = wv; }
          }
#pragma unroll
          for (int i = 0; i < 8; ++i) { const int t = w + 8 * i; PS[(row0 + t) * PSW + C_RW + 768 + hc] = (bf16)f2bf(eadd[i]); }
        }
        RW_FENCE();
    }
}
#undef RW_FENCE

__device__ __forceinline__ void rwkv_scan(const KA& A, const Ctx& F, int l, int b, int h) {
    bf16* PS = (bf16*)(F.ws + WS_PS);
    unsigned char* L = F.lds;
    const int tid = F.tid, lane = F.lane, w = F.wave, r32 = lane & 31, hh = lane >> 5;
    for (int o = tid; o < 2 * 9216 / 4; o += NTHREADS) ((unsigned*)L)[o] = 0u;
    __syncthreads();
    const int ta = (w >> 1) & 1, tb2 = w & 1;
    f32x16 Hacc = {};
#pragma unroll 1
    for (int j = 0; j < 64; ++j) {
        const int item = (b * 6 + h) * 64 + j; const size_t row0 = (size_t)b * SEQ + 64 * j;
        const unsigned char* HBc = L + (j & 1) * 9216; unsigned char* HBn = L + ((j + 1) & 1) * 9216;
        if (w < 4) {
            const bf16* MC = (const bf16*)(F.ws + WS_RMC) + (size_t)item * 4096; const bf16* NT = (const bf16*)(F.ws + WS_RNT) + (size_t)item * 4096; const float* GL = (const float*)(F.ws + WS_RGL) + (size_t)item * 64;
            bf16x8_t mf[4];
#pragma unroll
            for (int s = 0; s < 4; ++s) mf[s] = *(const bf16x8_t*)(MC + (32 * ta + r32) * 64 + 16 * s + 8 * hh);
#pragma unroll
            for (int g4 = 0; g4 < 4; ++g4) { const int c0 = 32 * ta + 8 * g4 + 4 * hh; const f32x4 gl = *(const f32x4*)(GL + c0); const v2u nv = *(const v2u*)(NT + (32 * tb2 + r32) * 64 + c0);
                Hacc[4 * g4 + 0] = Hacc[4 * g4 + 0] * gl[0] + bflo(nv.x); Hacc[4 * g4 + 1] = Hacc[4 * g4 + 1] * gl[1] + bfhi(nv.x); Hacc[4 * g4 + 2] = Hacc[4 * g4 + 2] * gl[2] + bflo(nv.y); Hacc[4 * g4 + 3] = Hacc[4 * g4 + 3] * gl[3] + bfhi(nv.y); }
#pragma unroll
            for (int s = 0; s < 4; ++s) Hacc = __builtin_amdgcn_mfma_f32_32x32x16_bf16(mf[s], ldfrag(HBc, 32 * tb2 + r32, s, hh), Hacc, 0, 0, 0);
            st_tileT(HBn, 32 * tb2 + r32, 32 * ta, Hacc, hh);
        } else if (w < 6) {
            const int t = 32 * tb2 + r32;
            const bf16* qd = PS + (row0 + t) * PSW + C_RW + h * 64; const bf16* yd = qd + 384; const bf16* ed = qd + 768; const bf16* EM = (const bf16*)(F.ws + WS_REM) + (size_t)item * 4096 + t * 64;
            bf16x8_t qf[4];
#pragma unroll
            for (int s = 0; s < 4; ++s) qf[s] = *(const bf16x8_t*)(qd + 16 * s + 8 * hh);
            f32x16 y[2];
#pragma unroll
            for (int it = 0; it < 2; ++it) {
#pragma unroll
                for (int g4 = 0; g4 < 4; ++g4) { const v2u yv = *(const v2u*)(yd + 32 * it + 8 * g4 + 4 * hh); y[it][4 * g4] = bflo(yv.x); y[it][4 * g4 + 1] = bfhi(yv.x); y[it][4 * g4 + 2] = bflo(yv.y); y[it][4 * g4 + 3] = bfhi(yv.y); }
#pragma unroll
                for (int s = 0; s < 4; ++s) y[it] = __builtin_amdgcn_mfma_f32_32x32x16_bf16(ldfrag(HBc, 32 * it + r32, s, hh), qf[s], y[it], 0, 0, 0);
            }
            float s1 = 0.f, s2 = 0.f;
#pragma unroll
            for (int it = 0; it < 2; ++it)
#pragma unroll
                for (int g = 0; g < 16; ++g) { s1 += y[it][g]; s2 += y[it][g] * y[it][g]; }
            s1 = xsum32(s1); s2 = xsum32(s2);
            const float mu = s1 * (1.0f / 64.0f); const float var = fmaxf(s2 * (1.0f / 64.0f) - mu * mu, 0.f); const float rs = 1.0f / sqrtf(var + GN_EPS);
            bf16* od = PS + (row0 + t) * PSW + C_RW + h * 64;
#pragma unroll
            for (int it = 0; it < 2; ++it)
#pragma unroll
                for (int g4 = 0; g4 < 4; ++g4) { const int i0 = 32 * it + 8 * g4 + 4 * hh; const v2u em = *(const v2u*)(EM + i0); const v2u ea = *(const v2u*)(ed + i0);
                    v2u wv; wv.x = cvtpk((y[it][4 * g4] - mu) * rs * bflo(em.x) + bflo(ea.x), (y[it][4 * g4 + 1] - mu) * rs * bfhi(em.x) + bfhi(ea.x));
                    wv.y = cvtpk((y[it][4 * g4 + 2] - mu) * rs * bflo(em.y) + bflo(ea.y), (y[it][4 * g4 + 3] - mu) * rs * bfhi(em.y) + bfhi(ea.y));
                    *(v2u*)(od + i0) = wv; }
        }
        __syncthreads();
    }
}
constexpr size_t SSG_TM = 0, SSG_GM = 131072, SSG_HM = 196608, SSG_LAM = 262144, SSG_BYTES = 263168;
constexpr size_t WS_SSM = WS_RGL + 1 * MiB;
static_assert(WS_SSM + 32 * SSG_BYTES <= 512 * MiB, "ssm matrices fit the workspace");
constexpr int ZS = 132;

__device__ __forceinline__ void ssm_prep(const KA& A, const Ctx& F, int l, int g) {
    float* L = (float*)F.lds;
    float* PWr = L, *PWi = L + 17 * 64, *BBr = L + 2 * 17 * 64, *BBi = BBr + 1024, *CCr = BBi + 1024, *CCi = CCr + 1024, *KE = CCi + 1024;
    unsigned char* base = F.ws + WS_SSM + (size_t)(l * 16 + g) * SSG_BYTES;
    const int tid = F.tid;
    __syncthreads();
    if (tid < 64) { const int p = tid;
        const float step = __expf(A.in(16)[l * 16 + g]);
        const float lr = A.in(14)[(size_t)l * 1024 + g * 64 + p], li = A.in(15)[(size_t)l * 1024 + g * 64 + p];
        const float ang = li * step;
        for (int m = 0; m <= 16; ++m) { float sn, cs; sincosf(ang * (float)m, &sn, &cs); const float mg = __expf(lr * step * (float)m); PWr[m * 64 + p] = mg * cs; PWi[m * 64 + p] = mg * sn; }
        const float are = PWr[64 + p], aim = PWi[64 + p];
        const float inv = 1.0f / (lr * lr + li * li);
        const float fre = ((are - 1.0f) * lr + aim * li) * inv, fim = (aim * lr - (are - 1.0f) * li) * inv;
        const float* br = A.in(17) + (size_t)l * 16384 + (size_t)(g * 64 + p) * 16, *bi = A.in(18) + (size_t)l * 16384 + (size_t)(g * 64 + p) * 16;
        for (int c = 0; c < 16; ++c) { BBr[p * 16 + c] = fre * br[c] - fim * bi[c]; BBi[p * 16 + c] = fre * bi[c] + fim * br[c]; }
        float* lam = (float*)(base + SSG_LAM); lam[p] = PWr[16 * 64 + p]; lam[64 + p] = PWi[16 * 64 + p];
    }
    for (int e = tid; e < 1024; e += NTHREADS) { CCr[e] = A.in(19)[(size_t)l * 16384 + g * 1024 + e]; CCi[e] = A.in(20)[(size_t)l * 16384 + g * 1024 + e]; }
    __syncthreads();
    for (int e = tid; e < 4096; e += NTHREADS) { const int tau = e >> 8, c = (e >> 4) & 15, cp = e & 15; float s = 0.f;
        for (int p = 0; p < 64; ++p) { const float wr = CCr[c * 64 + p] * PWr[tau * 64 + p] - CCi[c * 64 + p] * PWi[tau * 64 + p], wi = CCr[c * 64 + p] * PWi[tau * 64 + p] + CCi[c * 64 + p] * PWr[tau * 64 + p];
            s += wr * BBr[p * 16 + cp] - wi * BBi[p * 16 + cp]; }
        KE[e] = s; }
    __syncthreads();
    const float* dsk = A.in(21) + l * 256 + g * 16;
    bf16* TM = (bf16*)(base + SSG_TM); bf16* GM = (bf16*)(base + SSG_GM); bf16* HM = (bf16*)(base + SSG_HM);
    for (int e = tid; e < 65536; e += NTHREADS) { const int n = e >> 8, k = e & 255, tp = n >> 4, c = n & 15, sp = k >> 4, cp = k & 15;
        float v = (sp <= tp) ? KE[((tp - sp) << 8) + (c << 4) + cp] : 0.f; if (sp == tp && c == cp) v += dsk[c];
        TM[e] = (bf16)f2bf(v); }
    for (int e = tid; e < 32768; e += NTHREADS) { const int n = e >> 8, k = e & 255, p = n & 63, im = n >> 6, sp = k >> 4, cp = k & 15, m = 15 - sp;
        const float wr = PWr[m * 64 + p] * BBr[p * 16 + cp] - PWi[m * 64 + p] * BBi[p * 16 + cp], wi = PWr[m * 64 + p] * BBi[p * 16 + cp] + PWi[m * 64 + p] * BBr[p * 16 + cp];
        GM[e] = (bf16)f2bf(im ? wi : wr); }
    for (int e = tid; e < 32768; e += NTHREADS) { const int n = e >> 7, k = e & 127, tp = n >> 4, c = n & 15, p = k & 63, im = k >> 6, m = tp + 1;
        const float wr = CCr[c * 64 + p] * PWr[m * 64 + p] - CCi[c * 64 + p] * PWi[m * 64 + p], wi = CCr[c * 64 + p] * PWi[m * 64 + p] + CCi[c * 64 + p] * PWr[m * 64 + p];
        HM[e] = (bf16)f2bf(im ? -wi : wr); }
    __syncthreads();
}

__device__ __forceinline__ void ssm_v2(const KA& A, const Ctx& F, int l, int b, int g) {
    bf16* PS = (bf16*)(F.ws + WS_PS);
    float* ZF = (float*)F.lds;
    const unsigned char* base = F.ws + WS_SSM + (size_t)(l * 16 + g) * SSG_BYTES;
    const bf16* TM = (const bf16*)(base + SSG_TM); const bf16* GM = (const bf16*)(base + SSG_GM); const bf16* HM = (const bf16*)(base + SSG_HM); const float* lam = (const float*)(base + SSG_LAM);
    const int lane = F.lane, w = F.wave, r32 = lane & 31, hh = lane >> 5;
    const size_t tok0 = (size_t)b * SEQ + 512 * w;
    bf16x8_t uf[16];
    { const bf16* up = PS + (tok0 + 16 * r32) * PSW + C_SSM + 16 * g + 8 * hh;
#pragma unroll
      for (int s = 0; s < 16; ++s) uf[s] = *(const bf16x8_t*)(up + (size_t)s * PSW); }
#pragma unroll 1
    for (int nt = 0; nt < 4; ++nt) {
        f32x16 acc = {};
        const bf16* gp = GM + (size_t)(32 * nt + r32) * 256 + 8 * hh;
#pragma unroll
        for (int s = 0; s < 16; ++s) acc = __builtin_amdgcn_mfma_f32_32x32x16_bf16(uf[s], *(const bf16x8_t*)(gp + 16 * s), acc, 0, 0, 0);
#pragma unroll
        for (int q = 0; q < 16; ++q) ZF[(32 * w + crow16(q, hh)) * ZS + 32 * nt + r32] = acc[q];
    }
    __syncthreads();
    if (w == 0) { const float lr = lam[lane], li = lam[64 + lane]; float xr = 0.f, xi = 0.f;
#pragma unroll 8
        for (int j = 0; j < 256; ++j) { const float zr = ZF[j * ZS + lane], zi = ZF[j * ZS + 64 + lane];
            ZF[j * ZS + lane] = xr; ZF[j * ZS + 64 + lane] = xi;
            const float nr = lr * xr - li * xi + zr, ni = lr * xi + li * xr + zi; xr = nr; xi = ni; } }
    __syncthreads();
    bf16x8_t xf[8];
    { const float* zp = ZF + (32 * w + r32) * ZS + 8 * hh;
#pragma unroll
      for (int s = 0; s < 8; ++s) { const f32x4 a0 = *(const f32x4*)(zp + 16 * s), a1 = *(const f32x4*)(zp + 16 * s + 4);
          v4u pw; pw.x = cvtpk(a0[0], a0[1]); pw.y = cvtpk(a0[2], a0[3]); pw.z = cvtpk(a1[0], a1[1]); pw.w = cvtpk(a1[2], a1[3]); xf[s] = __builtin_bit_cast(bf16x8_t, pw); } }
#pragma unroll
    for (int nt = 0; nt < 8; ++nt) {
        f32x16 acc = {};
        const bf16* tp = TM + (size_t)(32 * nt + r32) * 256 + 8 * hh; const bf16* hp = HM + (size_t)(32 * nt + r32) * 128 + 8 * hh;
#pragma unroll
        for (int s = 0; s < 16; ++s) if (s <= 2 * nt + 1) acc = __builtin_amdgcn_mfma_f32_32x32x16_bf16(uf[s], *(const bf16x8_t*)(tp + 16 * s), acc, 0, 0, 0);
#pragma unroll
        for (int s = 0; s < 8; ++s) acc = __builtin_amdgcn_mfma_f32_32x32x16_bf16(xf[s], *(const bf16x8_t*)(hp + 16 * s), acc, 0, 0, 0);
        bf16* op = PS + (tok0 + 2 * nt + (r32 >> 4)) * PSW + C_SSM + 16 * g + (r32 & 15);
#pragma unroll
        for (int q = 0; q < 16; ++q) op[(size_t)(16 * crow16(q, hh)) * PSW] = (bf16)f2bf(gelu_tanh(acc[q]));
    }
    __syncthreads();
}
typedef GAS unsigned gu32;
#define RLX_AGENT __ATOMIC_RELAXED, __HIP_MEMORY_SCOPE_AGENT
#define XB_TMO      128
#define XB_XCNT(j)  (256  + 64 * (j))
#define XB_XSUB(j)  (1280 + 64 * (j))
#define XB_XGEN(j)  (2304 + 64 * (j))
#define XB_TOP      3328
#define XB_TOPGEN   3392
#define XCD_BAR_WORDS 3456
#define XB_SPIN_CAP (1u << 18)

__device__ __forceinline__ unsigned xb_ld(unsigned* p)              { return __hip_atomic_load(p, __ATOMIC_RELAXED, __HIP_MEMORY_SCOPE_AGENT); }
__device__ __forceinline__ unsigned xb_add(unsigned* p, unsigned v) { return __hip_atomic_fetch_add(p, v, __ATOMIC_RELAXED, __HIP_MEMORY_SCOPE_AGENT); }
__device__ __forceinline__ unsigned xb_xcc_id() { return (unsigned)__builtin_amdgcn_s_getreg((3 << 11) | 20) & 0xFu; }
#define XB_SPIN(cond, bar) do { unsigned _sp = 0; while (cond) { __builtin_amdgcn_s_sleep(1); \
    if ((++_sp & 255u) == 0u) { if (xb_ld(&(bar)[XB_TMO])) break; if (_sp > XB_SPIN_CAP) { atomicAdd(&(bar)[XB_TMO], 1u); break; } } } } while (0)

struct XcdBarrier {
    unsigned* bar; unsigned x;
    volatile LAS unsigned* st;
};

__device__ __forceinline__ XcdBarrier xcd_barrier_post(unsigned* bar, volatile LAS unsigned* st) {
    XcdBarrier b; b.bar = bar; b.x = xb_xcc_id(); b.st = st;
    if (threadIdx.x == 0) (void)xb_add(&bar[XB_XCNT(b.x)], 1u);
    return b;
}
__device__ __forceinline__ void xcd_barrier_complete(unsigned* bar, unsigned x, unsigned& nloc, unsigned& nx) {
    const unsigned G = gridDim.x * gridDim.y * gridDim.z;
    unsigned sum, cnt, mine, sp = 0u;
    for (;;) {
        sum = 0u; cnt = 0u; mine = 0u;
#pragma unroll
        for (unsigned j = 0; j < 16; ++j) { const unsigned c = xb_ld(&bar[XB_XCNT(j)]); sum += c; cnt += (c > 0u) ? 1u : 0u; mine = (j == x) ? c : mine; }
        if (sum == G) break;
        __builtin_amdgcn_s_sleep(1);
        if ((++sp & 255u) == 0u) { if (xb_ld(&bar[XB_TMO])) break; if (sp > XB_SPIN_CAP) { atomicAdd(&bar[XB_TMO], 1u); break; } }
    }
    nloc = mine > 0u ? mine : 1u; nx = cnt > 0u ? cnt : 1u;
}

__device__ __forceinline__ void xcd_barrier(const XcdBarrier& b) {
    asm volatile("s_waitcnt vmcnt(0)" ::: "memory");
    __syncthreads();
    if (threadIdx.x == 0) {
        unsigned* bar = b.bar;
        __builtin_amdgcn_s_waitcnt(0);
        unsigned nloc = b.st[0], nx = b.st[1];
        if (nloc == 0u) { xcd_barrier_complete(bar, b.x, nloc, nx); b.st[0] = nloc; b.st[1] = nx; }
        const unsigned old = xb_add(&bar[XB_XSUB(b.x)], 1u);
        const unsigned gen = old / nloc;
        if (old + 1u == (gen + 1u) * nloc) {
            __builtin_amdgcn_fence(__ATOMIC_RELEASE, "agent");
            asm volatile("s_waitcnt vmcnt(0)" ::: "memory");
            const unsigned og = xb_add(&bar[XB_TOP], 1u);
            const unsigned tg = og / nx;
            if (og + 1u == (tg + 1u) * nx) xb_add(&bar[XB_TOPGEN], 1u);
            else XB_SPIN(xb_ld(&bar[XB_TOPGEN]) == tg, bar);
            __builtin_amdgcn_fence(__ATOMIC_ACQUIRE, "agent");
            xb_add(&bar[XB_XGEN(b.x)], 1u);
            asm volatile("s_waitcnt vmcnt(0)" ::: "memory");
        } else {
            XB_SPIN(xb_ld(&bar[XB_XGEN(b.x)]) == gen, bar);
            __builtin_amdgcn_fence(__ATOMIC_ACQUIRE, "agent");
            asm volatile("s_waitcnt vmcnt(0)" ::: "memory");
        }
    }
    __syncthreads();
}

constexpr int PPL = 10, NPH = 2 + DEPTH * PPL;

__device__ __forceinline__ void run_phase(const KA& A, const Ctx& F, int ph) {
    PG8_LAS unsigned char* lds3 = (PG8_LAS unsigned char*)F.lds;
    bf16* XN = (bf16*)(F.ws + WS_XN); bf16* PS = (bf16*)(F.ws + WS_PS); bf16* SO = (bf16*)(F.ws + WS_SO);
    const int l = (ph - 1) / PPL, k = (ph == 0) ? 20 : (ph == NPH - 1 ? 21 : (ph - 1) % PPL);
    unsigned char* wl = F.ws + WS_W + (size_t)l * W_LAYER;
    const float* hin = (l == 0) ? A.in(0) : F.out;
    int ngemm = 0;
    if (k == 20) { phase_prep(A, F); for (int it = F.bid; it < 32; it += F.G) ssm_prep(A, F, it >> 4, it & 15); }
    else if (k == 21) phase_rmsnorm<true>(A, F, F.out, A.in(31), F.out);
    else if (k == 0) phase_rmsnorm<false>(A, F, hin, A.in(1) + l * D, XN);
    else if (k == 7) phase_rmsnorm<false>(A, F, F.out, A.in(28) + l * D, XN);
    else if (k == 2) rwkv_p1(A, F, l);
    else if (k == 3) {
        if (F.bid < 48) rwkv_scan(A, F, l, F.bid / 6, F.bid % 6);
        else if (F.bid < 176) { const int it = F.bid - 48; ssm_v2(A, F, l, it / 16, it % 16); }
        else attn_v2(A, F, F.bid - 176, F.G - 176);
    }
    else if (k == 4) { attn_finalize(A, F); ngemm = 1; }
    else if (k == 5) ngemm = 3;
    else ngemm = 1;
#pragma unroll 1
    for (int gi = 0; gi < ngemm; ++gi) {
        pg8::Gemm g; pg8::EpiAny E; E.kind = 0; E.gi = gi; E.ws = F.ws; E.base = hin; E.out = F.out;
        if (k == 1) { g = pg8::Gemm{XN, (const bf16*)(wl + WO_IN), NIN, D, D}; E.kind = 0; }
        else if (k == 4) { g = pg8::Gemm{PS + C_SSM, (const bf16*)(wl + WO_GLU), 512, 256, PSW}; E.kind = 4; }
        else if (k == 5) { E.kind = 1;
            if (gi == 0) g = pg8::Gemm{PS + C_Q, (const bf16*)(wl + WO_BA), D, 384, PSW};
            else if (gi == 1) g = pg8::Gemm{PS + C_RW, (const bf16*)(wl + WO_BR), D, 384, PSW};
            else g = pg8::Gemm{SO, (const bf16*)(wl + WO_BS), D, 256, 256}; }
        else if (k == 6) { g = pg8::Gemm{XN, (const bf16*)(wl + WO_OUT), D, D, D}; E.kind = 2; }
        else if (k == 8) { g = pg8::Gemm{XN, (const bf16*)(wl + WO_GU), 2 * FFH, D, D}; E.kind = 3; }
        else { g = pg8::Gemm{PS, (const bf16*)(wl + WO_DN), D, FFH, FFH}; E.kind = 2; E.base = F.out; }
        pg8::StaticOrder S; S.init(g.N, F.G, F.bid);
        pg8::gemm_phase<pg8::EpiAny, pg8::StaticOrder, true>(lds3, g, S, E);
    }
}

static_assert(pg8::EP_XN == WS_XN && pg8::EP_PS == WS_PS && pg8::EP_GT == WS_GT && pg8::EP_SO == WS_SO && pg8::EP_BR == WS_BR, "epilogue workspace offsets");

__global__ void __launch_bounds__(NTHREADS, 2) mega_fwd(Args args) {
    extern __shared__ __attribute__((aligned(16))) unsigned char lds[];
#if ONE_LAUNCH
    volatile LAS unsigned* misc = (volatile LAS unsigned*)((LAS unsigned char*)lds + MISC_OFF);
    if (threadIdx.x < 32) misc[threadIdx.x] = 0u;
    __syncthreads();
    XcdBarrier bar = xcd_barrier_post((unsigned*)(args.ws + WS_CTL) + CW_BAR, misc + 8);
#endif
#pragma unroll 1
    for (int ph = args.ph_lo; ph < args.ph_hi; ++ph) {
        int nrep_ = 1;
#ifdef REP_MASK
        { const int kk_ = (ph == 0 || ph == NPH - 1) ? 99 : (ph - 1) % PPL; const int ll_ = (ph - 1) / PPL;
          if ((kk_ < 16) && ((REP_MASK >> kk_) & 1) && !(kk_ == 6 && ll_ == 1)) nrep_ = 2; }
#endif
#pragma unroll 1
        for (int rp_ = 0; rp_ < nrep_; ++rp_) {
            KA A; A.p = (kptr_t)__builtin_amdgcn_kernarg_segment_ptr(); asm volatile("" : "+s"(A.p));
            int tid = threadIdx.x, bid = blockIdx.x, G = gridDim.x; asm volatile("" : "+v"(tid), "+s"(bid), "+s"(G));
            Ctx F;
            F.lds = lds; F.ws = A.ws(); F.out = A.out();
            F.tid = tid; F.lane = tid & 63; F.wave = __builtin_amdgcn_readfirstlane(tid >> 6); F.G = G; F.bid = bid;
            run_phase(A, F, ph);
            __syncthreads();
        }
#if ONE_LAUNCH
        if (ph + 1 < args.ph_hi) {
#ifdef EXTRA_SYNCS
            for (int e_ = 0; e_ < EXTRA_SYNCS; ++e_) xcd_barrier(bar);
#endif
            if (ph == 0) { __threadfence(); cg::this_grid().sync(); }
            else xcd_barrier(bar); }
#endif
    }
}

extern "C" void kernel_launch(void* const* d_in, const int* in_sizes, int n_in, void* d_out, int out_size, void* d_ws, size_t ws_size, hipStream_t stream) {
    static int grid = 0;
    if (grid == 0) {
        if (n_in != 32 || in_sizes[0] != T * D || out_size != T * D || ws_size < WS_END) { fprintf(stderr, "kernel_launch: unexpected shapes (n_in %d, in0 %d, out %d, ws %zu); nothing launched\n", n_in, n_in > 0 ? in_sizes[0] : -1, out_size, ws_size); grid = -1; return; }
        int dev = 0, cus = 0, per_cu = 0;
        if (hipGetDevice(&dev) != hipSuccess || hipDeviceGetAttribute(&cus, hipDeviceAttributeMultiprocessorCount, dev) != hipSuccess) { grid = -1; return; }
        if (hipFuncSetAttribute((const void*)mega_fwd, hipFuncAttributeMaxDynamicSharedMemorySize, LDS_BYTES) != hipSuccess) { fprintf(stderr, "kernel_launch: hipFuncSetAttribute failed\n"); grid = -1; return; }
        if (hipOccupancyMaxActiveBlocksPerMultiprocessor(&per_cu, (const void*)mega_fwd, NTHREADS, LDS_BYTES) != hipSuccess || per_cu < 1) { fprintf(stderr, "kernel_launch: occupancy query says %d\n", per_cu); per_cu = 1; }
        (void)hipGetLastError();
        grid = cus;
        if (grid < 200) { fprintf(stderr, "kernel_launch: needs >= 200 CUs, got %d\n", grid); grid = -1; return; }
    }
    if (grid < 0) return;
    if (hipMemsetAsync((char*)d_ws + WS_CTL, 0, CTL_ZERO_BYTES, stream) != hipSuccess) { fprintf(stderr, "kernel_launch: hipMemsetAsync failed\n"); return; }
    Args a{};
    for (int i = 0; i < 32; ++i) a.in[i] = (const float*)d_in[i];
    a.out = (float*)d_out; a.ws = (unsigned char*)d_ws;
#if ONE_LAUNCH
    a.ph_lo = 0; a.ph_hi = NPH;
    void* kargs[] = {&a};
    hipError_t e = hipLaunchCooperativeKernel((const void*)mega_fwd, dim3(grid), dim3(NTHREADS), kargs, LDS_BYTES, stream);
    if (e != hipSuccess) fprintf(stderr, "kernel_launch: cooperative launch failed: %s (grid %d)\n", hipGetErrorString(e), grid);
#else
    for (int ph = 0; ph < NPH; ++ph) {
        a.ph_lo = ph; a.ph_hi = ph + 1;
        hipLaunchKernelGGL(mega_fwd, dim3(grid), dim3(NTHREADS), LDS_BYTES, stream, a);
    }
#endif
}
```

Before: 4.176 ms.

## Split RWKV scan output into a separate phase and prefetch scan operands

The serial RWKV chunk scan now only carries the state forward. It prefetches the per-chunk operands several chunks ahead and writes each chunk's starting state to workspace. The output readout with group norm moves to a new parallel pass that runs in the attention-finalize phase, so it is spread across all blocks instead of waves sharing the serial loop. Several transcendental calls (tanh in GELU, log1p, sincos) are also swapped for fast intrinsics, and dry-run and store-masking hooks are added for profiling. The changes cost extra workspace traffic for the stored states and some accuracy from the fast math.

```diff
diff --git a/kernel.hip b/kernel.hip
--- a/kernel.hip
+++ b/kernel.hip
@@ -288,9 +288,13 @@
 };
 static_assert(sizeof(Args) == 280, "Args layout");
 
+#ifndef DRY_SEL
+#define DRY_SEL 0
+#endif
 struct Ctx {
     unsigned char* lds; unsigned char* ws; float* out;
     int tid, lane, wave, G, bid;
+    int dry;
 };
 
 __device__ __forceinline__ void tr_item(const float* W, int ldw, int K, int nblk, bf16* WT, int goff, float* scr, int item, int lane) {
@@ -403,7 +407,7 @@
         const float al = __expf(lm - mx) / (__expf(l0 - mx) + __expf(l1 - mx) + __expf(l2 - mx));
         v4u* p = (v4u*)(PS + (size_t)bt * PSW + C_Q + h * 64) + c; v4u w = *p;
         w.x = pk2(bflo(w.x) * al, bfhi(w.x) * al); w.y = pk2(bflo(w.y) * al, bfhi(w.y) * al); w.z = pk2(bflo(w.z) * al, bfhi(w.z) * al); w.w = pk2(bflo(w.w) * al, bfhi(w.w) * al);
-        *p = w;
+        if (!(F.dry && (DRY_SEL & 4))) *p = w;
     }
 }
 
@@ -500,7 +504,7 @@
     }
 }
 
-__device__ __forceinline__ float gelu_tanh(float x) { const float u = 0.7978845608028654f * (x + 0.044715f * x * x * x); return 0.5f * x * (1.0f + tanhf(u)); }
+__device__ __forceinline__ float gelu_tanh(float x) { const float u = 0.7978845608028654f * (x + 0.044715f * x * x * x); const float th = 1.0f - 2.0f / (__expf(2.0f * u) + 1.0f); return 0.5f * x * (1.0f + th); }
 __device__ __forceinline__ void ssm_v1(const KA& A, const Ctx& F, int l, int b, int g) {
     bf16* PS = (bf16*)(F.ws + WS_PS);
     float* L = (float*)F.lds;
@@ -629,8 +633,8 @@
         for (int dt = 0; dt < 2; ++dt)
 #pragma unroll
             for (int g4 = 0; g4 < 4; ++g4) { v2u wv; wv.x = cvtpk(o[dt][4 * g4 + 0] * il, o[dt][4 * g4 + 1] * il); wv.y = cvtpk(o[dt][4 * g4 + 2] * il, o[dt][4 * g4 + 3] * il);
-                *(v2u*)(op + 32 * dt + 8 * g4) = wv; }
-        if (hh == 0) LSE[(tb + (size_t)(i0 + 32 * w + q) * dil) * 6 + h] = mx * 0.125f + __logf(l);
+                if (!(F.dry && (DRY_SEL & 2))) *(v2u*)(op + 32 * dt + 8 * g4) = wv; }
+        if (hh == 0 && !(F.dry && (DRY_SEL & 2))) LSE[(tb + (size_t)(i0 + 32 * w + q) * dil) * 6 + h] = mx * 0.125f + __logf(l);
         __syncthreads();
     }
 }
@@ -683,13 +687,18 @@
     const bf16* W2T = (const bf16*)(wl + WO_W2); const bf16* A2T = (const bf16*)(wl + WO_A2); const bf16* G2T = (const bf16*)(wl + WO_G2);
     const float* mix = A.in(3) + (size_t)l * 1408;
     int tid = F.tid, lane = F.lane, r32 = lane & 31, hh = lane >> 5; const int w = F.wave;
+#ifdef SECD
+    const int sec_ = F.dry ? SECD : 0xFFFF;
+#else
+    constexpr int sec_ = 0xFFFF;
+#endif
 #define RW_FENCE() do { __syncthreads(); asm volatile("" : "+v"(tid)); lane = tid & 63; r32 = lane & 31; hh = lane >> 5; hc = h * 64 + lane; } while (0)
 #pragma unroll 1
     for (int item = F.bid; item < RW_ITEMS; item += F.G) {
         const int j = item & 63, h = (item >> 6) % 6, b = item / 384;
         const size_t row0 = (size_t)b * SEQ + 64 * j;
         int hc = h * 64 + lane;
-        if (SEC & 1) {
+        if (sec_ & 1) {
             const int tl = (w & 3), ct = tl >> 1, tt = tl & 1;
             const size_t grow = row0 + 32 * tt + r32; const bool first = (j == 0) && (tt == 0) && (r32 == 0);
             if (w < 4) {
@@ -728,33 +737,33 @@
                 rr[i] = cr + (pr - cr) * mr; kn[i] = ck + (pk - ck) * mk; vv[i] = cv + (pv - cv) * mv; }
         }
         RW_FENCE();
-        if (SEC & 2) {
+        if (sec_ & 2) {
             const float* WLp = (const float*)(L + RL_WLF); const float* ALp = (const float*)(L + RL_ALF); const float* G = (const float*)(L + RL_GF); float* LW = (float*)(L + RL_LW);
             const float w0c = A.in(4)[l * 384 + hc], a0c = A.in(6)[l * 384 + hc], kkc = A.in(9)[l * 384 + hc], kac = A.in(10)[l * 384 + hc], rkc = A.in(11)[l * 384 + hc];
             const float lnw = A.in(12)[l * 384 + hc], lnb = A.in(13)[l * 384 + hc];
             bf16* EM = (bf16*)(F.ws + WS_REM) + (size_t)item * 4096;
 #pragma unroll
             for (int i = 0; i < 8; ++i) { const int t = w + 8 * i; const int o = t * 64 + lane;
-                const float x = -(w0c + WLp[o]); const float sp = (x > 20.f) ? x : log1pf(__expf(x)); const float wv = -sp - 0.5f;
+                const float x = -(w0c + WLp[o]); const float sp = (x > 20.f) ? x : __logf(1.0f + __expf(x)); const float wv = -sp - 0.5f;
                 LW[o] = -__expf(wv);
                 const float av = sigm(a0c + ALp[o]); const float gv = G[o];
                 float kq = kn[i] * kkc; const float nrm = sqrtf(wave_sum(kq * kq)); kq = kq / fmaxf(nrm, 1e-12f);
                 const float knew = kn[i] * (1.0f + (av - 1.0f) * kac);
                 const float bon = wave_sum(rr[i] * knew * rkc);
                 kk[i] = kq; bb[i] = kq * av; kn[i] = knew;
-                EM[o] = (bf16)f2bf(lnw * gv); eadd[i] = (lnb + bon * vv[i]) * gv; }
+                if (!(F.dry && (DRY_SEL & 1))) EM[o] = (bf16)f2bf(lnw * gv); eadd[i] = (lnb + bon * vv[i]) * gv; }
         }
         RW_FENCE();
-        if ((SEC & 4) && w == 0) { float* LW = (float*)(L + RL_LW); float c[64];
+        if ((sec_ & 4) && w == 0) { float* LW = (float*)(L + RL_LW); float c[64];
 #pragma unroll
             for (int t = 0; t < 64; ++t) c[t] = LW[t * 64 + lane];
 #pragma unroll
             for (int t = 1; t < 64; ++t) c[t] += c[t - 1];
 #pragma unroll
             for (int t = 0; t < 64; ++t) LW[t * 64 + lane] = c[t];
-            ((float*)(F.ws + WS_RGL))[(size_t)item * 64 + lane] = __expf(c[63]); }
+            if (!(F.dry && (DRY_SEL & 1))) ((float*)(F.ws + WS_RGL))[(size_t)item * 64 + lane] = __expf(c[63]); }
         RW_FENCE();
-        if (SEC & 8) {
+        if (sec_ & 8) {
             const float* CU = (const float*)(L + RL_LW); const float cl = CU[63 * 64 + lane];
             bf16* At = (bf16*)(L + RL_A), *Bt = (bf16*)(L + RL_B), *Kt = (bf16*)(L + RL_K), *Rt = (bf16*)(L + RL_R);
             bf16* ATt = (bf16*)(L + RL_AT), *VTt = (bf16*)(L + RL_VT), *BHt = (bf16*)(L + RL_BHT), *KHt = (bf16*)(L + RL_KHT);
@@ -770,7 +779,7 @@
         }
         RW_FENCE();
 #pragma unroll
-        for (int rep = 0; rep < ((SEC & 16) ? 2 : 0); ++rep) { const int job = w + 8 * rep, prod = job >> 2, tt = (job >> 1) & 1, st = job & 1;
+        for (int rep = 0; rep < ((sec_ & 16) ? 2 : 0); ++rep) { const int job = w + 8 * rep, prod = job >> 2, tt = (job >> 1) & 1, st = job & 1;
             f32x16 acc = {};
             acc = mm64(acc, L + ((prod & 1) ? RL_K : RL_B), 32 * st, L + ((prod & 2) ? RL_R : RL_A), 32 * tt, 4, lane);
             const int t = 32 * tt + r32; const int incl = prod >> 1;
@@ -782,7 +791,7 @@
             } else st_tileT(L + (prod == 1 ? RL_AAK : (prod == 2 ? RL_ARB : RL_ARK)), t, 32 * st, acc, hh);
         }
         RW_FENCE();
-        if (SEC & 32) {
+        if (sec_ & 32) {
             const float* AF = (const float*)(L + RL_AABF); float* TF = (float*)(L + RL_TF); float* PB = (float*)(L + RL_PB);
             if (w == 0) {
                 const int I = lane >> 4, jc = lane & 15; float x[16];
@@ -815,24 +824,24 @@
             for (int e = 0; e < 8; ++e) { const int o = tid + NTHREADS * e, t = o >> 6, s = o & 63; TB[t * TS + s] = ((s >> 4) > (t >> 4)) ? (bf16)0 : (bf16)f2bf(TF[o]); }
         }
         RW_FENCE();
-        if (SEC & 64) { const int mat = w >> 2, tl = w & 3, tt = tl >> 1, nt = tl & 1;
+        if (sec_ & 64) { const int mat = w >> 2, tl = w & 3, tt = tl >> 1, nt = tl & 1;
           f32x16 acc = {};
           acc = mm64(acc, L + RL_TB, 32 * tt, L + (mat ? RL_XT : RL_AT), 32 * nt, tt ? 4 : 2, lane);
           st_tileT(L + (mat ? RL_UT : RL_WT), 32 * nt + r32, 32 * tt, acc, hh); }
         RW_FENCE();
-        if (SEC & 128) { const int tl = w & 3, ta = tl >> 1, tb2 = tl & 1;
+        if (sec_ & 128) { const int tl = w & 3, ta = tl >> 1, tb2 = tl & 1;
           if (w < 4) {
               f32x16 acc = {};
               acc = mm64(acc, L + RL_WT, 32 * ta, L + RL_BHT, 32 * tb2, 4, lane);
               bf16* MC = (bf16*)(F.ws + WS_RMC) + (size_t)item * 4096;
 #pragma unroll
-              for (int g4 = 0; g4 < 4; ++g4) { v2u wv; wv.x = cvtpk(acc[4 * g4], acc[4 * g4 + 1]); wv.y = cvtpk(acc[4 * g4 + 2], acc[4 * g4 + 3]); *(v2u*)(MC + (32 * tb2 + r32) * 64 + 32 * ta + 8 * g4 + 4 * hh) = wv; }
+              for (int g4 = 0; g4 < 4; ++g4) { v2u wv; wv.x = cvtpk(acc[4 * g4], acc[4 * g4 + 1]); wv.y = cvtpk(acc[4 * g4 + 2], acc[4 * g4 + 3]); if (!(F.dry && (DRY_SEL & 1))) *(v2u*)(MC + (32 * tb2 + r32) * 64 + 32 * ta + 8 * g4 + 4 * hh) = wv; }
               f32x16 an = {};
               an = mm64(an, L + RL_BHT, 32 * ta, L + RL_UT, 32 * tb2, 4, lane);
               an = mm64(an, L + RL_KHT, 32 * ta, L + RL_VT, 32 * tb2, 4, lane);
               bf16* NT = (bf16*)(F.ws + WS_RNT) + (size_t)item * 4096;
 #pragma unroll
-              for (int g4 = 0; g4 < 4; ++g4) { v2u wv; wv.x = cvtpk(an[4 * g4], an[4 * g4 + 1]); wv.y = cvtpk(an[4 * g4 + 2], an[4 * g4 + 3]); *(v2u*)(NT + (32 * tb2 + r32) * 64 + 32 * ta + 8 * g4 + 4 * hh) = wv; }
+              for (int g4 = 0; g4 < 4; ++g4) { v2u wv; wv.x = cvtpk(an[4 * g4], an[4 * g4 + 1]); wv.y = cvtpk(an[4 * g4 + 2], an[4 * g4 + 3]); if (!(F.dry && (DRY_SEL & 1))) *(v2u*)(NT + (32 * tb2 + r32) * 64 + 32 * ta + 8 * g4 + 4 * hh) = wv; }
           } else {
               f32x16 acc = {};
               acc = mm64(acc, L + RL_WT, 32 * ta, L + RL_ARB, 32 * tb2, tb2 ? 4 : 2, lane);
@@ -840,76 +849,108 @@
               bf16* qd = PS + (row0 + t) * PSW + C_RW + h * 64;
 #pragma unroll
               for (int g4 = 0; g4 < 4; ++g4) { const int c0 = 32 * ta + 8 * g4 + 4 * hh; const v2u rv = *(const v2u*)(Rt + t * TS + c0);
-                  v2u wv; wv.x = cvtpk(acc[4 * g4] + bflo(rv.x), acc[4 * g4 + 1] + bfhi(rv.x)); wv.y = cvtpk(acc[4 * g4 + 2] + bflo(rv.y), acc[4 * g4 + 3] + bfhi(rv.y)); *(v2u*)(qd + c0) = wv; }
+                  v2u wv; wv.x = cvtpk(acc[4 * g4] + bflo(rv.x), acc[4 * g4 + 1] + bfhi(rv.x)); wv.y = cvtpk(acc[4 * g4 + 2] + bflo(rv.y), acc[4 * g4 + 3] + bfhi(rv.y)); if (!(F.dry && (DRY_SEL & 1))) *(v2u*)(qd + c0) = wv; }
               f32x16 ay = {};
               ay = mm64(ay, L + RL_UT, 32 * ta, L + RL_ARB, 32 * tb2, tb2 ? 4 : 2, lane);
               ay = mm64(ay, L + RL_VT, 32 * ta, L + RL_ARK, 32 * tb2, tb2 ? 4 : 2, lane);
               bf16* yd = PS + (row0 + t) * PSW + C_RW + 384 + h * 64;
 #pragma unroll
-              for (int g4 = 0; g4 < 4; ++g4) { v2u wv; wv.x = cvtpk(ay[4 * g4], ay[4 * g4 + 1]); wv.y = cvtpk(ay[4 * g4 + 2], ay[4 * g4 + 3]); *(v2u*)(yd + 32 * ta + 8 * g4 + 4 * hh) = wv; }
+              for (int g4 = 0; g4 < 4; ++g4) { v2u wv; wv.x = cvtpk(ay[4 * g4], ay[4 * g4 + 1]); wv.y = cvtpk(ay[4 * g4 + 2], ay[4 * g4 + 3]); if (!(F.dry && (DRY_SEL & 1))) *(v2u*)(yd + 32 * ta + 8 * g4 + 4 * hh) = wv; }
           }
 #pragma unroll
-          for (int i = 0; i < 8; ++i) { const int t = w + 8 * i; PS[(row0 + t) * PSW + C_RW + 768 + hc] = (bf16)f2bf(eadd[i]); }
+          for (int i = 0; i < 8; ++i) { const int t = w + 8 * i; if (!(F.dry && (DRY_SEL & 1))) PS[(row0 + t) * PSW + C_RW + 768 + hc] = (bf16)f2bf(eadd[i]); }
         }
         RW_FENCE();
     }
 }
 #undef RW_FENCE
 
+constexpr int RW_PF = 4;
+constexpr size_t WS_RHS = WS_XN;
+struct ScanOps { bf16x8_t mf[4]; f32x4 gl[4]; v2u nv[4]; };
+__device__ __forceinline__ void scan_load(ScanOps& o, const unsigned char* ws, int item, int ta, int tb2, int r32, int hh) {
+    const bf16* MC = (const bf16*)(ws + WS_RMC) + (size_t)item * 4096; const bf16* NT = (const bf16*)(ws + WS_RNT) + (size_t)item * 4096; const float* GL = (const float*)(ws + WS_RGL) + (size_t)item * 64;
+#pragma unroll
+    for (int s = 0; s < 4; ++s) o.mf[s] = *(const bf16x8_t*)(MC + (32 * ta + r32) * 64 + 16 * s + 8 * hh);
+#pragma unroll
+    for (int g4 = 0; g4 < 4; ++g4) { const int c0 = 32 * ta + 8 * g4 + 4 * hh; o.gl[g4] = *(const f32x4*)(GL + c0); o.nv[g4] = *(const v2u*)(NT + (32 * tb2 + r32) * 64 + c0); }
+}
 __device__ __forceinline__ void rwkv_scan(const KA& A, const Ctx& F, int l, int b, int h) {
-    bf16* PS = (bf16*)(F.ws + WS_PS);
     unsigned char* L = F.lds;
     const int tid = F.tid, lane = F.lane, w = F.wave, r32 = lane & 31, hh = lane >> 5;
     for (int o = tid; o < 2 * 9216 / 4; o += NTHREADS) ((unsigned*)L)[o] = 0u;
     __syncthreads();
+    const bool act = w < 4;
     const int ta = (w >> 1) & 1, tb2 = w & 1;
+    const int item0 = (b * 6 + h) * 64;
+    bf16* HS = (bf16*)(F.ws + WS_RHS) + (size_t)item0 * 4096;
     f32x16 Hacc = {};
-#pragma unroll 1
-    for (int j = 0; j < 64; ++j) {
-        const int item = (b * 6 + h) * 64 + j; const size_t row0 = (size_t)b * SEQ + 64 * j;
-        const unsigned char* HBc = L + (j & 1) * 9216; unsigned char* HBn = L + ((j + 1) & 1) * 9216;
-        if (w < 4) {
-            const bf16* MC = (const bf16*)(F.ws + WS_RMC) + (size_t)item * 4096; const bf16* NT = (const bf16*)(F.ws + WS_RNT) + (size_t)item * 4096; const float* GL = (const float*)(F.ws + WS_RGL) + (size_t)item * 64;
-            bf16x8_t mf[4];
-#pragma unroll
-            for (int s = 0; s < 4; ++s) mf[s] = *(const bf16x8_t*)(MC + (32 * ta + r32) * 64 + 16 * s + 8 * hh);
-#pragma unroll
-            for (int g4 = 0; g4 < 4; ++g4) { const int c0 = 32 * ta + 8 * g4 + 4 * hh; const f32x4 gl = *(const f32x4*)(GL + c0); const v2u nv = *(const v2u*)(NT + (32 * tb2 + r32) * 64 + c0);
-                Hacc[4 * g4 + 0] = Hacc[4 * g4 + 0] * gl[0] + bflo(nv.x); Hacc[4 * g4 + 1] = Hacc[4 * g4 + 1] * gl[1] + bfhi(nv.x); Hacc[4 * g4 + 2] = Hacc[4 * g4 + 2] * gl[2] + bflo(nv.y); Hacc[4 * g4 + 3] = Hacc[4 * g4 + 3] * gl[3] + bfhi(nv.y); }
-#pragma unroll
-            for (int s = 0; s < 4; ++s) Hacc = __builtin_amdgcn_mfma_f32_32x32x16_bf16(mf[s], ldfrag(HBc, 32 * tb2 + r32, s, hh), Hacc, 0, 0, 0);
+    ScanOps ops[RW_PF];
+#pragma unroll
+    for (int p = 0; p < RW_PF; ++p) if (act) scan_load(ops[p], F.ws, item0 + p, ta, tb2, r32, hh);
+#pragma unroll 1
+    for (int j0 = 0; j0 < 64; j0 += RW_PF) {
+#pragma unroll
+        for (int p = 0; p < RW_PF; ++p) { const int j = j0 + p;
+            const unsigned char* HBc = L + (p & 1) * 9216; unsigned char* HBn = L + ((p + 1) & 1) * 9216;
+            if (act) {
+            if (!(F.dry && (DRY_SEL & 2))) {
+#pragma unroll
+                for (int g4 = 0; g4 < 4; ++g4) { v2u wv; wv.x = cvtpk(Hacc[4 * g4], Hacc[4 * g4 + 1]); wv.y = cvtpk(Hacc[4 * g4 + 2], Hacc[4 * g4 + 3]); *(v2u*)(HS + (size_t)j * 4096 + (32 * tb2 + r32) * 64 + 32 * ta + 8 * g4 + 4 * hh) = wv; } }
+            const ScanOps cur = ops[p];
+            if (j + RW_PF < 64) scan_load(ops[p], F.ws, item0 + j + RW_PF, ta, tb2, r32, hh);
+#pragma unroll
+            for (int g4 = 0; g4 < 4; ++g4) { Hacc[4 * g4 + 0] = Hacc[4 * g4 + 0] * cur.gl[g4][0] + bflo(cur.nv[g4].x); Hacc[4 * g4 + 1] = Hacc[4 * g4 + 1] * cur.gl[g4][1] + bfhi(cur.nv[g4].x);
+                Hacc[4 * g4 + 2] = Hacc[4 * g4 + 2] * cur.gl[g4][2] + bflo(cur.nv[g4].y); Hacc[4 * g4 + 3] = Hacc[4 * g4 + 3] * cur.gl[g4][3] + bfhi(cur.nv[g4].y); }
+#pragma unroll
+            for (int s = 0; s < 4; ++s) Hacc = __builtin_amdgcn_mfma_f32_32x32x16_bf16(cur.mf[s], ldfrag(HBc, 32 * tb2 + r32, s, hh), Hacc, 0, 0, 0);
             st_tileT(HBn, 32 * tb2 + r32, 32 * ta, Hacc, hh);
-        } else if (w < 6) {
-            const int t = 32 * tb2 + r32;
-            const bf16* qd = PS + (row0 + t) * PSW + C_RW + h * 64; const bf16* yd = qd + 384; const bf16* ed = qd + 768; const bf16* EM = (const bf16*)(F.ws + WS_REM) + (size_t)item * 4096 + t * 64;
-            bf16x8_t qf[4];
-#pragma unroll
-            for (int s = 0; s < 4; ++s) qf[s] = *(const bf16x8_t*)(qd + 16 * s + 8 * hh);
-            f32x16 y[2];
-#pragma unroll
-            for (int it = 0; it < 2; ++it) {
-#pragma unroll
-                for (int g4 = 0; g4 < 4; ++g4) { const v2u yv = *(const v2u*)(yd + 32 * it + 8 * g4 + 4 * hh); y[it][4 * g4] = bflo(yv.x); y[it][4 * g4 + 1] = bfhi(yv.x); y[it][4 * g4 + 2] = bflo(yv.y); y[it][4 * g4 + 3] = bfhi(yv.y); }
-#pragma unroll
-                for (int s = 0; s < 4; ++s) y[it] = __builtin_amdgcn_mfma_f32_32x32x16_bf16(ldfrag(HBc, 32 * it + r32, s, hh), qf[s], y[it], 0, 0, 0);
             }
-            float s1 = 0.f, s2 = 0.f;
-#pragma unroll
-            for (int it = 0; it < 2; ++it)
-#pragma unroll
-                for (int g = 0; g < 16; ++g) { s1 += y[it][g]; s2 += y[it][g] * y[it][g]; }
-            s1 = xsum32(s1); s2 = xsum32(s2);
-            const float mu = s1 * (1.0f / 64.0f); const float var = fmaxf(s2 * (1.0f / 64.0f) - mu * mu, 0.f); const float rs = 1.0f / sqrtf(var + GN_EPS);
-            bf16* od = PS + (row0 + t) * PSW + C_RW + h * 64;
-#pragma unroll
-            for (int it = 0; it < 2; ++it)
-#pragma unroll
-                for (int g4 = 0; g4 < 4; ++g4) { const int i0 = 32 * it + 8 * g4 + 4 * hh; const v2u em = *(const v2u*)(EM + i0); const v2u ea = *(const v2u*)(ed + i0);
-                    v2u wv; wv.x = cvtpk((y[it][4 * g4] - mu) * rs * bflo(em.x) + bflo(ea.x), (y[it][4 * g4 + 1] - mu) * rs * bfhi(em.x) + bfhi(ea.x));
-                    wv.y = cvtpk((y[it][4 * g4 + 2] - mu) * rs * bflo(em.y) + bflo(ea.y), (y[it][4 * g4 + 3] - mu) * rs * bfhi(em.y) + bfhi(ea.y));
-                    *(v2u*)(od + i0) = wv; }
-        }
-        __syncthreads();
+            asm volatile("s_waitcnt lgkmcnt(0)" ::: "memory");
+            __builtin_amdgcn_s_barrier();
+            asm volatile("" ::: "memory");
+        }
+    }
+}
+
+__device__ __forceinline__ void rwkv_p3(const KA& A, const Ctx& F) {
+    bf16* PS = (bf16*)(F.ws + WS_PS);
+    const int lane = F.lane, w = F.wave, r32 = lane & 31, hh = lane >> 5, tb2 = w & 1;
+#pragma unroll 1
+    for (int it4 = F.bid; it4 < RW_ITEMS / 4; it4 += F.G) {
+        const int item = it4 * 4 + (w >> 1); const int j = item & 63, h = (item >> 6) % 6, b = item / 384;
+        const size_t row0 = (size_t)b * SEQ + 64 * j;
+        const int t = 32 * tb2 + r32;
+        const bf16* qd = PS + (row0 + t) * PSW + C_RW + h * 64; const bf16* yd = qd + 384; const bf16* ed = qd + 768; const bf16* EM = (const bf16*)(F.ws + WS_REM) + (size_t)item * 4096 + t * 64;
+        const bf16* HS = (const bf16*)(F.ws + WS_RHS) + (size_t)item * 4096;
+        bf16x8_t qf[4], hf[2][4];
+#pragma unroll
+        for (int s = 0; s < 4; ++s) { qf[s] = *(const bf16x8_t*)(qd + 16 * s + 8 * hh); hf[0][s] = *(const bf16x8_t*)(HS + r32 * 64 + 16 * s + 8 * hh); hf[1][s] = *(const bf16x8_t*)(HS + (32 + r32) * 64 + 16 * s + 8 * hh); }
+        f32x16 y[2]; v2u em[2][4], ea[2][4];
+#pragma unroll
+        for (int it = 0; it < 2; ++it)
+#pragma unroll
+            for (int g4 = 0; g4 < 4; ++g4) { const int i0 = 32 * it + 8 * g4 + 4 * hh; const v2u yv = *(const v2u*)(yd + i0); em[it][g4] = *(const v2u*)(EM + i0); ea[it][g4] = *(const v2u*)(ed + i0);
+                y[it][4 * g4] = bflo(yv.x); y[it][4 * g4 + 1] = bfhi(yv.x); y[it][4 * g4 + 2] = bflo(yv.y); y[it][4 * g4 + 3] = bfhi(yv.y); }
+#pragma unroll
+        for (int it = 0; it < 2; ++it)
+#pragma unroll
+            for (int s = 0; s < 4; ++s) y[it] = __builtin_amdgcn_mfma_f32_32x32x16_bf16(hf[it][s], qf[s], y[it], 0, 0, 0);
+        float s1 = 0.f, s2 = 0.f;
+#pragma unroll
+        for (int it = 0; it < 2; ++it)
+#pragma unroll
+            for (int g = 0; g < 16; ++g) { s1 += y[it][g]; s2 += y[it][g] * y[it][g]; }
+        s1 = xsum32(s1); s2 = xsum32(s2);
+        const float mu = s1 * (1.0f / 64.0f); const float var = fmaxf(s2 * (1.0f / 64.0f) - mu * mu, 0.f); const float rs = 1.0f / sqrtf(var + GN_EPS);
+        bf16* od = PS + (row0 + t) * PSW + C_RW + h * 64;
+#pragma unroll
+        for (int it = 0; it < 2; ++it)
+#pragma unroll
+            for (int g4 = 0; g4 < 4; ++g4) { const int i0 = 32 * it + 8 * g4 + 4 * hh; const v2u emv = em[it][g4], eav = ea[it][g4];
+                v2u wv; wv.x = cvtpk((y[it][4 * g4] - mu) * rs * bflo(emv.x) + bflo(eav.x), (y[it][4 * g4 + 1] - mu) * rs * bfhi(emv.x) + bfhi(eav.x));
+                wv.y = cvtpk((y[it][4 * g4 + 2] - mu) * rs * bflo(emv.y) + bflo(eav.y), (y[it][4 * g4 + 3] - mu) * rs * bfhi(emv.y) + bfhi(eav.y));
+                if (!(F.dry && (DRY_SEL & 4))) *(v2u*)(od + i0) = wv; }
     }
 }
 constexpr size_t SSG_TM = 0, SSG_GM = 131072, SSG_HM = 196608, SSG_LAM = 262144, SSG_BYTES = 263168;
@@ -927,7 +968,7 @@
         const float step = __expf(A.in(16)[l * 16 + g]);
         const float lr = A.in(14)[(size_t)l * 1024 + g * 64 + p], li = A.in(15)[(size_t)l * 1024 + g * 64 + p];
         const float ang = li * step;
-        for (int m = 0; m <= 16; ++m) { float sn, cs; sincosf(ang * (float)m, &sn, &cs); const float mg = __expf(lr * step * (float)m); PWr[m * 64 + p] = mg * cs; PWi[m * 64 + p] = mg * sn; }
+        for (int m = 0; m <= 16; ++m) { const float sn = __sinf(ang * (float)m), cs = __cosf(ang * (float)m); const float mg = __expf(lr * step * (float)m); PWr[m * 64 + p] = mg * cs; PWi[m * 64 + p] = mg * sn; }
         const float are = PWr[64 + p], aim = PWi[64 + p];
         const float inv = 1.0f / (lr * lr + li * li);
         const float fre = ((are - 1.0f) * lr + aim * li) * inv, fim = (aim * lr - (are - 1.0f) * li) * inv;
@@ -998,7 +1039,7 @@
         for (int s = 0; s < 8; ++s) acc = __builtin_amdgcn_mfma_f32_32x32x16_bf16(xf[s], *(const bf16x8_t*)(hp + 16 * s), acc, 0, 0, 0);
         bf16* op = PS + (tok0 + 2 * nt + (r32 >> 4)) * PSW + C_SSM + 16 * g + (r32 & 15);
 #pragma unroll
-        for (int q = 0; q < 16; ++q) op[(size_t)(16 * crow16(q, hh)) * PSW] = (bf16)f2bf(gelu_tanh(acc[q]));
+        for (int q = 0; q < 16; ++q) { const bf16 gv_ = (bf16)f2bf(gelu_tanh(acc[q])); if (!(F.dry && (DRY_SEL & 2))) op[(size_t)(16 * crow16(q, hh)) * PSW] = gv_; }
     }
     __syncthreads();
 }
@@ -1091,7 +1132,7 @@
         else if (F.bid < 176) { const int it = F.bid - 48; ssm_v2(A, F, l, it / 16, it % 16); }
         else attn_v2(A, F, F.bid - 176, F.G - 176);
     }
-    else if (k == 4) { attn_finalize(A, F); ngemm = 1; }
+    else if (k == 4) { rwkv_p3(A, F); attn_finalize(A, F); ngemm = 1; }
     else if (k == 5) ngemm = 3;
     else ngemm = 1;
 #pragma unroll 1
@@ -1134,17 +1175,17 @@
             int tid = threadIdx.x, bid = blockIdx.x, G = gridDim.x; asm volatile("" : "+v"(tid), "+s"(bid), "+s"(G));
             Ctx F;
             F.lds = lds; F.ws = A.ws(); F.out = A.out();
-            F.tid = tid; F.lane = tid & 63; F.wave = __builtin_amdgcn_readfirstlane(tid >> 6); F.G = G; F.bid = bid;
+            F.tid = tid; F.lane = tid & 63; F.wave = __builtin_amdgcn_readfirstlane(tid >> 6); F.G = G; F.bid = bid; F.dry = (nrep_ == 2 && rp_ == 0) ? 1 : 0;
             run_phase(A, F, ph);
             __syncthreads();
         }
 #if ONE_LAUNCH
         if (ph + 1 < args.ph_hi) {
 #ifdef EXTRA_SYNCS
-            for (int e_ = 0; e_ < EXTRA_SYNCS; ++e_) xcd_barrier(bar);
+            for (int e_ = 0; e_ < EXTRA_SYNCS; ++e_) { XcdBarrier b2 = bar; asm volatile("" : "+s"(b2.bar)); xcd_barrier(b2); }
 #endif
             if (ph == 0) { __threadfence(); cg::this_grid().sync(); }
-            else xcd_barrier(bar); }
+            else { XcdBarrier b2 = bar; asm volatile("" : "+s"(b2.bar)); xcd_barrier(b2); } }
 #endif
     }
 }
```

Measured after the change: 3.866 ms. 1.08x faster.
